# Optimization experiments

Hardware: AMD Instinct MI355X
Metric: run time of the kernel (lower is better)

The kernel has to match this reference:

```python
"""One layer of a chunk-causal hybrid streaming-encoder trunk (Griffin-style parallel gated branches).

Inputs:  x   (BATCH, SEQ, D_MODEL) float32 residual stream
         mem (BATCH, N_MEM, D_MODEL) float32 fixed memory tokens
         per-layer parameters stacked on a leading DEPTH axis.
Output:  (BATCH, SEQ, D_MODEL).

Per layer:
  h = RMSNorm(x)
  z = h @ W_in   (one combined projection; columns partitioned among GLA / Diff / memory-query heads)
  branch A: gated linear attention (GLA, chunked, forward recurrence, low-rank data-dependent decay)
  branch B: differential softmax attention, QK-norm, NoPE, block-causal chunk mask, 128-query blocks
  branch C: cross-attention from the frames into the 256 memory tokens (4 heads, QK-norm)
  each branch -> D_MODEL via its own projection; merged by per-channel sigmoid gates from h
  x = x + W_out(merged)
  x = x + SwiGLU(RMSNorm(x))
"""
import math
import jax, jax.numpy as jnp
from jax import lax

D_MODEL = 2048
BATCH = 2
SEQ = 4096
DEPTH = 1

CHUNK = 64
N_MEM = 256
BRANCH_WIDTH = D_MODEL // 2
N_BRANCH = 3
GLA_HEADS = 4
GLA_DK = (D_MODEL // 4) // GLA_HEADS
GLA_DV = BRANCH_WIDTH // GLA_HEADS
GLA_RANK = 16
GLA_GATE_NORM = 16.0
DIFF_HEADS = 4
DIFF_DV = BRANCH_WIDTH // DIFF_HEADS
DIFF_DH = DIFF_DV // 2
Q_BLOCK = 128
MEM_HEADS = 4
MEM_DH = BRANCH_WIDTH // MEM_HEADS
_FF_RAW = -(-8 * D_MODEL // 3)
D_FF = -(-_FF_RAW // 256) * 256

NORM_EPS = 1e-6
NEG_INF = -1e30

IN_SIZES = (
    GLA_HEADS * GLA_DK,
    GLA_HEADS * GLA_DK,
    GLA_HEADS * GLA_DV,
    GLA_HEADS * GLA_DV,
    GLA_RANK,
    DIFF_HEADS * 2 * DIFF_DH,
    DIFF_HEADS * 2 * DIFF_DH,
    DIFF_HEADS * DIFF_DV,
    MEM_HEADS * MEM_DH,
)


def rms_norm(x, g):
    xf = x.astype(jnp.float32)
    y = xf * lax.rsqrt(jnp.mean(xf * xf, axis=-1, keepdims=True) + NORM_EPS)
    return (y * g.astype(jnp.float32)).astype(x.dtype)


def split_cols(z, sizes):
    parts, start = [], 0
    for s in sizes:
        parts.append(z[..., start:start + s])
        start += s
    return parts


def gla_mixer(q, k, v, g, a_low, w_alpha_up, b_alpha, norm_g):
    """Gated linear attention: S_t = diag(alpha_t) S_{t-1} + k_t^T v_t, o_t = q_t S_t.
    q,k: (B,S,H*dk); v,g: (B,S,H*dv); a_low: (B,S,R). Returns (B,S,H*dv)."""
    B, S, _ = q.shape
    N = S // CHUNK
    f32 = jnp.float32
    log_a = jax.nn.log_sigmoid((a_low @ w_alpha_up + b_alpha).astype(f32)) / GLA_GATE_NORM

    def heads(t, d):
        return t.reshape(B, N, CHUNK, GLA_HEADS, d).transpose(0, 3, 1, 2, 4)

    qh = heads(q, GLA_DK).astype(f32) * (GLA_DK ** -0.5)
    kh = heads(k, GLA_DK).astype(f32)
    vh = heads(v, GLA_DV).astype(f32)
    bcum = jnp.cumsum(heads(log_a, GLA_DK), axis=3)
    b_last = bcum[:, :, :, -1:, :]
    q_dec = qh * jnp.exp(bcum)
    k_dec = kh * jnp.exp(-bcum)
    causal = jnp.tril(jnp.ones((CHUNK, CHUNK), dtype=bool))
    att = jnp.where(causal, jnp.einsum('bhnld,bhnmd->bhnlm', q_dec, k_dec), 0.0)
    o_intra = jnp.einsum('bhnlm,bhnmv->bhnlv', att, vh)
    k_tail = kh * jnp.exp(b_last - bcum)
    inc = jnp.einsum('bhnld,bhnlv->nbhdv', k_tail, vh)
    decay = jnp.exp(b_last[:, :, :, 0, :]).transpose(2, 0, 1, 3)

    def step(state, inp):
        dec, add = inp
        return dec[..., None] * state + add, state

    s0 = jnp.zeros((B, GLA_HEADS, GLA_DK, GLA_DV), f32)
    _, s_prev = lax.scan(step, s0, (decay, inc))
    o_inter = jnp.einsum('bhnld,nbhdv->bhnlv', q_dec, s_prev)
    o = (o_intra + o_inter).transpose(0, 2, 3, 1, 4).reshape(B, S, GLA_HEADS, GLA_DV)
    o = rms_norm(o, norm_g).reshape(B, S, GLA_HEADS * GLA_DV)
    return (o * jax.nn.silu(g.astype(f32))).astype(q.dtype)


def diff_mixer(q, k, v, qn_g, kn_g, lq1, lk1, lq2, lk2, subln_g, lam_init):
    """Differential attention (softmax(q1k1) - lambda softmax(q2k2)) V with block-causal chunk mask.
    q,k: (B,S,H*2*dh); v: (B,S,H*dv). Returns (B,S,H*dv)."""
    B, S, _ = q.shape
    f32 = jnp.float32
    qh = rms_norm(q.reshape(B, S, DIFF_HEADS, 2, DIFF_DH), qn_g).transpose(0, 2, 3, 1, 4)
    kh = rms_norm(k.reshape(B, S, DIFF_HEADS, 2, DIFF_DH), kn_g).transpose(0, 2, 3, 1, 4)
    vh = v.reshape(B, S, DIFF_HEADS, DIFF_DV).transpose(0, 2, 1, 3)
    lam = (jnp.exp(jnp.sum(lq1 * lk1).astype(f32)) - jnp.exp(jnp.sum(lq2 * lk2).astype(f32))
           + lam_init)
    nb = S // Q_BLOCK
    q_blocks = qh.reshape(B, DIFF_HEADS, 2, nb, Q_BLOCK, DIFF_DH).transpose(3, 0, 1, 2, 4, 5)
    k_chunk = jnp.arange(S) // CHUNK
    scale = DIFF_DH ** -0.5

    def one_block(args):
        qb, blk = args
        q_chunk = (blk * Q_BLOCK + jnp.arange(Q_BLOCK)) // CHUNK
        mask = k_chunk[None, :] <= q_chunk[:, None]
        s = jnp.einsum('bhjqd,bhjkd->bhjqk', qb, kh).astype(f32) * scale
        p = jax.nn.softmax(jnp.where(mask, s, NEG_INF), axis=-1)
        a = p[:, :, 0] - lam * p[:, :, 1]
        return jnp.einsum('bhqk,bhkv->bhqv', a.astype(vh.dtype), vh)

    o = lax.map(one_block, (q_blocks, jnp.arange(nb)))
    o = o.transpose(1, 0, 3, 2, 4).reshape(B, S, DIFF_HEADS, DIFF_DV)
    o = rms_norm(o, subln_g) * (1.0 - lam_init)
    return o.reshape(B, S, DIFF_HEADS * DIFF_DV)


def mem_cross_attention(q, mem_n, w_mem_kv, qn_g, kn_g):
    """Frames attend into the memory tokens. q: (B,S,H*dh); mem_n: (B,M,D). Returns (B,S,H*dh)."""
    B, S, _ = q.shape
    M = mem_n.shape[1]
    qh = rms_norm(q.reshape(B, S, MEM_HEADS, MEM_DH), qn_g)
    km, vm = jnp.split(mem_n @ w_mem_kv, 2, axis=-1)
    kh = rms_norm(km.reshape(B, M, MEM_HEADS, MEM_DH), kn_g)
    vh = vm.reshape(B, M, MEM_HEADS, MEM_DH)
    s = jnp.einsum('bshd,bmhd->bhsm', qh, kh).astype(jnp.float32) * (MEM_DH ** -0.5)
    p = jax.nn.softmax(s, axis=-1).astype(vh.dtype)
    o = jnp.einsum('bhsm,bmhd->bshd', p, vh)
    return o.reshape(B, S, MEM_HEADS * MEM_DH)


def setup_inputs(seed: int = 0) -> dict:
    key = jax.random.key(seed)
    ks = jax.random.split(key, 32)
    f32 = jnp.float32
    L = DEPTH
    d_in = sum(IN_SIZES)

    def nrm(k, shape, scale):
        return jax.random.normal(k, shape, f32) * scale

    def gain(k, shape):
        return 1.0 + 0.02 * jax.random.normal(k, shape, f32)

    return {
        "x": nrm(ks[0], (BATCH, SEQ, D_MODEL), 1.0),
        "mem": nrm(ks[1], (BATCH, N_MEM, D_MODEL), 1.0),
        "norm_mix_g": gain(ks[2], (L, D_MODEL)),
        "norm_mem_g": gain(ks[3], (L, D_MODEL)),
        "w_in": nrm(ks[4], (L, D_MODEL, d_in), D_MODEL ** -0.5),
        "gla_w_alpha_up": nrm(ks[5], (L, GLA_RANK, GLA_HEADS * GLA_DK), GLA_RANK ** -0.5),
        "gla_b_alpha": nrm(ks[6], (L, GLA_HEADS * GLA_DK), 0.1),
        "gla_norm_g": gain(ks[7], (L, GLA_DV)),
        "diff_q_norm_g": gain(ks[8], (L, DIFF_DH)),
        "diff_k_norm_g": gain(ks[9], (L, DIFF_DH)),
        "diff_lambda_q1": nrm(ks[10], (L, DIFF_DH), 0.1),
        "diff_lambda_k1": nrm(ks[11], (L, DIFF_DH), 0.1),
        "diff_lambda_q2": nrm(ks[12], (L, DIFF_DH), 0.1),
        "diff_lambda_k2": nrm(ks[13], (L, DIFF_DH), 0.1),
        "diff_subln_g": gain(ks[14], (L, DIFF_DV)),
        "mem_q_norm_g": gain(ks[15], (L, MEM_DH)),
        "mem_k_norm_g": gain(ks[16], (L, MEM_DH)),
        "w_mem_kv": nrm(ks[17], (L, D_MODEL, 2 * MEM_HEADS * MEM_DH), D_MODEL ** -0.5),
        "w_branch": nrm(ks[18], (L, N_BRANCH, BRANCH_WIDTH, D_MODEL), BRANCH_WIDTH ** -0.5),
        "w_gate": nrm(ks[19], (L, D_MODEL, N_BRANCH * D_MODEL), D_MODEL ** -0.5),
        "b_gate": nrm(ks[20], (L, N_BRANCH * D_MODEL), 0.02),
        "w_out": nrm(ks[21], (L, D_MODEL, D_MODEL), D_MODEL ** -0.5),
        "norm_ffn_g": gain(ks[22], (L, D_MODEL)),
        "w_ffn_in": nrm(ks[23], (L, D_MODEL, 2 * D_FF), D_MODEL ** -0.5),
        "w_ffn_down": nrm(ks[24], (L, D_FF, D_MODEL), D_FF ** -0.5),
    }


def reference(x, mem, norm_mix_g, norm_mem_g, w_in, gla_w_alpha_up, gla_b_alpha, gla_norm_g,
              diff_q_norm_g, diff_k_norm_g, diff_lambda_q1, diff_lambda_k1, diff_lambda_q2,
              diff_lambda_k2, diff_subln_g, mem_q_norm_g, mem_k_norm_g, w_mem_kv, w_branch,
              w_gate, b_gate, w_out, norm_ffn_g, w_ffn_in, w_ffn_down):
    B, S, D = x.shape
    for l in range(DEPTH):
        lam_init = 0.8 - 0.6 * math.exp(-0.3 * l)
        h = rms_norm(x, norm_mix_g[l])
        z = h @ w_in[l]
        (g_q, g_k, g_v, g_g, g_a, d_q, d_k, d_v, m_q) = split_cols(z, IN_SIZES)
        y_gla = gla_mixer(g_q, g_k, g_v, g_g, g_a, gla_w_alpha_up[l], gla_b_alpha[l], gla_norm_g[l])
        y_diff = diff_mixer(d_q, d_k, d_v, diff_q_norm_g[l], diff_k_norm_g[l],
                            diff_lambda_q1[l], diff_lambda_k1[l], diff_lambda_q2[l],
                            diff_lambda_k2[l], diff_subln_g[l], lam_init)
        y_mem = mem_cross_attention(m_q, rms_norm(mem, norm_mem_g[l]), w_mem_kv[l],
                                    mem_q_norm_g[l], mem_k_norm_g[l])
        y = jnp.stack([y_gla.astype(x.dtype), y_diff.astype(x.dtype), y_mem.astype(x.dtype)],
                      axis=2)
        proj = jnp.einsum('bsiw,iwd->bsid', y, w_branch[l])
        gates = jax.nn.sigmoid((h @ w_gate[l] + b_gate[l]).astype(jnp.float32))
        gates = gates.reshape(B, S, N_BRANCH, D).astype(proj.dtype)
        merged = jnp.sum(gates * proj, axis=2)
        x = x + (merged @ w_out[l]).astype(x.dtype)
        hf = rms_norm(x, norm_ffn_g[l])
        f_gate, f_up = jnp.split(hf @ w_ffn_in[l], 2, axis=-1)
        x = x + ((jax.nn.silu(f_gate) * f_up) @ w_ffn_down[l]).astype(x.dtype)
    return x
```

## Files before the change

kernel.hip:

```cpp
#include <hip/hip_runtime.h>
#include <cstdio>
#include <cstdint>

#ifndef MK_N_LAUNCHES
#define MK_N_LAUNCHES 1
#endif

#define WGM_P1 3
#define WGM_P3 3
#define WGM_P4 3
#define WGM_P5 3
#define WGM_P6 3
#define LAS __attribute__((address_space(3)))
#define GAS __attribute__((address_space(1)))
typedef unsigned short bf16;
typedef short bf16x8 __attribute__((ext_vector_type(8)));
typedef short s16x4 __attribute__((ext_vector_type(4)));
typedef float f32x2 __attribute__((ext_vector_type(2)));
typedef float f32x4 __attribute__((ext_vector_type(4)));
typedef float f32x16 __attribute__((ext_vector_type(16)));
typedef unsigned u32x2 __attribute__((ext_vector_type(2)));
typedef unsigned u32x4 __attribute__((ext_vector_type(4)));
typedef __bf16 bf16x2_t __attribute__((ext_vector_type(2)));
typedef GAS unsigned gu32;

constexpr int BATCH = 2, SEQ = 4096, DM = 2048, TOK = BATCH * SEQ;
constexpr int NMEM = 256, MEMROWS = BATCH * NMEM;
constexpr int DFF = 5632;
constexpr int NZ = 7680;
constexpr int NGT = 6144;
constexpr int N1 = NZ + NGT;
constexpr int ZQ_GLA = 0, ZK_GLA = 512, ZV_GLA = 1024, ZG_GLA = 2048, ZQ_DIFF = 3072, ZK_DIFF = 4096, ZV_DIFF = 5120, ZQ_MEM = 6144, ZA_GLA = 7168;
constexpr int WIN_LD = 7184;
constexpr float NORM_EPS = 1e-6f;
constexpr float LAM_INIT = 0.2f;
constexpr float LOG2E = 1.4426950408889634f;

constexpr size_t MiB = 1u << 20;
constexpr size_t WS_CTL = 0, CTL_ZERO_BYTES = 32768;
constexpr size_t WS_RINVX = 1 * MiB;
constexpr size_t WS_RINVM = WS_RINVX + 32768;
constexpr size_t WS_SC = WS_RINVM + 4096;
constexpr size_t WS_SS8 = WS_SC + 4096;
constexpr size_t WS_DEC = WS_SS8 + 262144;
static_assert(WS_DEC + 262144 <= 2 * MiB, "small region");
constexpr size_t WS_WOT = 2 * MiB;
constexpr size_t WS_WBT = 10 * MiB;
constexpr size_t WS_KVM = 22 * MiB;
constexpr size_t WS_RA = 24 * MiB;
constexpr size_t WS_W1T = WS_RA;
constexpr size_t WS_WG8 = WS_RA + 30 * MiB;
constexpr size_t WS_XQ = WS_RA + 42 * MiB;
constexpr size_t WS_YMEM = WS_RA + 44 * MiB;
constexpr size_t OUT_XB = 32 * MiB;
constexpr size_t WS_WKVT = WS_RA + 90 * MiB;
constexpr size_t WS_MEMB = WS_RA + 98 * MiB;
constexpr size_t WS_WFIT = WS_RA;
constexpr size_t WS_WFDT = WS_RA + 44 * MiB;
constexpr size_t WS_SB = WS_RA + 66 * MiB;
constexpr size_t WS_RZ = 128 * MiB;
constexpr size_t WS_Z = WS_RZ;
constexpr size_t WS_PART = WS_RZ;
constexpr size_t WS_MERGED = WS_RZ + 64 * MiB;
constexpr size_t WS_ACT = WS_RZ;
constexpr size_t WS_RG = 248 * MiB;
constexpr size_t WS_GATES = WS_RG;
constexpr size_t WS_X1B = WS_RG;
constexpr size_t WS_END = 344 * MiB;
constexpr int CW_TMO = 0, CW_BAR = 4096;

constexpr int RING_BYTES = 131072;
constexpr int LDS_BYTES = 163840;
constexpr int LDSCTL_OFF = LDS_BYTES - 1024, MISC_OFF = LDSCTL_OFF + 320;
constexpr int NWAVES = 8;

#define LDS_WAIT() asm volatile("s_waitcnt lgkmcnt(0)" ::: "memory")
#define VM_WAIT() asm volatile("s_waitcnt vmcnt(0)" ::: "memory")
#define RLX_AGENT __ATOMIC_RELAXED, __HIP_MEMORY_SCOPE_AGENT
__device__ __forceinline__ unsigned pk2(float lo, float hi) { f32x2 v = {lo, hi}; bf16x2_t b = __builtin_convertvector(v, bf16x2_t); return __builtin_bit_cast(unsigned, b); }
__device__ __forceinline__ float bflo(unsigned u) { return __uint_as_float(u << 16); }
__device__ __forceinline__ float bfhi(unsigned u) { return __uint_as_float(u & 0xffff0000u); }
__device__ __forceinline__ float bf1(bf16 v) { return __uint_as_float((unsigned)v << 16); }
__device__ __forceinline__ float fexp2(float x) { return __builtin_amdgcn_exp2f(x); }
__device__ __forceinline__ float fexp(float x) { return __builtin_amdgcn_exp2f(x * LOG2E); }
__device__ __forceinline__ float flog(float x) { return __builtin_amdgcn_logf(x) * 0.6931471805599453f; }
__device__ __forceinline__ float frcp(float x) { return __builtin_amdgcn_rcpf(x); }
__device__ __forceinline__ float frsq(float x) { return __builtin_amdgcn_rsqf(x); }
__device__ __forceinline__ float sigmoidf_(float x) { return frcp(1.0f + fexp(-x)); }
__device__ __forceinline__ float logsigmoidf_(float x) { return fminf(x, 0.f) - flog(1.0f + fexp(-fabsf(x))); }
__device__ __forceinline__ float wave_sum(float v) {
#pragma unroll
    for (int o = 1; o < 64; o <<= 1) v += __shfl_xor(v, o);
    return v;
}
__device__ __forceinline__ float wave_max(float v) {
#pragma unroll
    for (int o = 1; o < 64; o <<= 1) v = fmaxf(v, __shfl_xor(v, o));
    return v;
}
typedef short v4i16_t __attribute__((ext_vector_type(4)));
__device__ __forceinline__ s16x4 ldtr(LAS const unsigned char* p) { return __builtin_bit_cast(s16x4, __builtin_amdgcn_ds_read_tr16_b64_v4i16((LAS v4i16_t*)p)); }
__device__ __forceinline__ bf16x8 trfrag(LAS const unsigned char* p, int four_rows) {
    const s16x4 lo = ldtr(p), hi = ldtr(p + four_rows);
    return (bf16x8){lo[0], lo[1], lo[2], lo[3], hi[0], hi[1], hi[2], hi[3]};
}
__device__ __forceinline__ int crow(int r, int hi) { return (r & 3) + 8 * (r >> 2) + 4 * hi; }
#define MFMA32(a, b, c) __builtin_amdgcn_mfma_f32_32x32x16_bf16((a), (b), (c), 0, 0, 0)

namespace pg8 {
constexpr int BM = 256, BK = 64, HALF = 128, HTB = HALF * BK * 2, STAGE_BYTES = 8 * HTB, NXCD = 8, WGM = 8;
__host__ __device__ __forceinline__ int lds_byte(int r, int c) { const int st = (r >> 4) * 2 + (c >> 5), rr = r & 15, cc = c & 31, ob = rr * 64 + cc * 2; return st * 1024 + (ob ^ (((ob >> 9) & 1) << 5)); }
__host__ __device__ __forceinline__ void stage_rc(int b, int& R, int& C) { const int st = b / 1024, sb = b % 1024, swz = sb ^ (((sb >> 9) & 1) << 5); R = (st >> 1) * 16 + swz / 64; C = (st & 1) * 32 + (swz % 64) / 2; }
__host__ __device__ __forceinline__ int perm32(int rho) { const int n = rho >> 4, i = rho & 15; return 8 * (i >> 2) + 4 * n + (i & 3); }

struct Unit { int pm, pn, sub; };
struct TileMap {
    int nM, nN, nwg, wgm;
    __device__ __forceinline__ void init(int M, int N, int wgm_) { nM = M / BM; nN = N / BM; nwg = nM * nN; wgm = wgm_; }
    __device__ __forceinline__ void map(int L, int& pm, int& pn) const {
        int wgid = L; { const int q = nwg / NXCD, r = nwg % NXCD, xcd = wgid % NXCD, off = wgid / NXCD; wgid = (xcd < r ? xcd * (q + 1) : r * (q + 1) + (xcd - r) * q) + off; }
        const int nig = wgm * nN, gid = wgid / nig, fm = gid * wgm, gsz = (nM - fm) < wgm ? (nM - fm) : wgm;
        pm = fm + ((wgid % nig) % gsz); pn = (wgid % nig) / gsz;
    }
};
struct SchedPlain {
    TileMap tm; int G, c; const char* A; const char* B; size_t tstep;
    __device__ __forceinline__ bool next(int i, Unit& u) const { const long L = (long)i * G + c; if (L >= tm.nwg) return false; tm.map((int)L, u.pm, u.pn); u.sub = 0; return true; }
    __device__ __forceinline__ const char* aptr(const Unit& u) const { return A + (size_t)u.pm * tstep; }
    __device__ __forceinline__ const char* bptr(const Unit& u) const { return B + (size_t)u.pn * tstep; }
};
struct SchedP1 {
    TileMap tm; int G, c; const char* A; const char* B; const char* A2; const char* B2; size_t tstep;
    __device__ __forceinline__ bool next(int i, Unit& u) const {
        long L = (long)i * G + c; if (L < tm.nwg) { tm.map((int)L, u.pm, u.pn); u.sub = 0; return true; }
        L -= tm.nwg; if (L < 16) { u.pm = (int)(L & 1); u.pn = (int)(L >> 1); u.sub = 1; return true; } return false; }
    __device__ __forceinline__ const char* aptr(const Unit& u) const { return (u.sub ? A2 : A) + (size_t)u.pm * tstep; }
    __device__ __forceinline__ const char* bptr(const Unit& u) const { return (u.sub ? B2 : B) + (size_t)u.pn * tstep; }
};
struct SchedP3 {
    TileMap tm; int G, c; const char* A; const char* A2; const char* B; size_t tstep, astride, bstride;
    __device__ __forceinline__ bool next(int i, Unit& u) const { const int t = i / 3; const long L = (long)t * G + c; if (L >= tm.nwg) return false; tm.map((int)L, u.pm, u.pn); u.sub = i - 3 * t; return true; }
    __device__ __forceinline__ const char* aptr(const Unit& u) const { return (u.sub == 2 ? A2 : A + (size_t)u.sub * astride) + (size_t)u.pm * tstep; }
    __device__ __forceinline__ const char* bptr(const Unit& u) const { return B + (size_t)u.sub * bstride + (size_t)u.pn * tstep; }
};

typedef f32x4 Acc[2][2][4][2];

struct Epi1 {
    static constexpr bool PERM = true, AFTER_DRAIN = false;
    bf16* Z; bf16* GT; bf16* KVM; const float* rinvx; const float* rinvm; const float* b_alpha; const float* b_gate;
    __device__ __forceinline__ void operator()(const Acc& acc, const Unit& u, int wr, int wc, int fr, int fq) const {
        const int row0 = u.pm * BM + wr * 64 + fr; const int colt = u.pn * BM + wc * 32 + 8 * fq;
        int kind; bf16* base; int ld; const float* bias = nullptr; const float* rv = rinvx;
        if (u.sub) { kind = 0; base = KVM + colt; ld = 2048; rv = rinvm; }
        else if (u.pn < 28) { kind = 0; base = Z + colt; ld = NZ; }
        else if (u.pn < 30) { kind = 1; base = Z + colt; ld = NZ; bias = b_alpha + (colt - ZA_GLA); }
        else { kind = 2; base = GT + (colt - NZ); ld = NGT; bias = b_gate + (colt - NZ); }
        f32x4 bv[2][2];
#pragma unroll
        for (int bj = 0; bj < 2; ++bj)
#pragma unroll
            for (int n = 0; n < 2; ++n) bv[bj][n] = bias ? *(const f32x4*)(bias + bj * HALF + 4 * n) : (f32x4){0.f, 0.f, 0.f, 0.f};
        float rsv[2][4];
#pragma unroll
        for (int ai = 0; ai < 2; ++ai)
#pragma unroll
            for (int m = 0; m < 4; ++m) rsv[ai][m] = rv[row0 + ai * HALF + m * 16];
#pragma unroll
        for (int ai = 0; ai < 2; ++ai)
#pragma unroll
            for (int m = 0; m < 4; ++m) { const int row = row0 + ai * HALF + m * 16; const float rs = rsv[ai][m]; bf16* rowp = base + (size_t)row * ld;
#pragma unroll
                for (int bj = 0; bj < 2; ++bj) { f32x4 v0 = acc[ai][bj][m][0] * rs + bv[bj][0], v1 = acc[ai][bj][m][1] * rs + bv[bj][1];
                    if (kind == 1) {
#pragma unroll
                        for (int e = 0; e < 4; ++e) { v0[e] = logsigmoidf_(v0[e]) * 0.0625f; v1[e] = logsigmoidf_(v1[e]) * 0.0625f; } }
                    else if (kind == 2) {
#pragma unroll
                        for (int e = 0; e < 4; ++e) { v0[e] = sigmoidf_(v0[e]); v1[e] = sigmoidf_(v1[e]); } }
                    u32x4 w; w.x = pk2(v0[0], v0[1]); w.y = pk2(v0[2], v0[3]); w.z = pk2(v1[0], v1[1]); w.w = pk2(v1[2], v1[3]);
                    *(u32x4*)(rowp + bj * HALF) = w; } }
    }
};
struct EpiG {
    static constexpr bool PERM = true, AFTER_DRAIN = false;
    unsigned char* GT; const float* rinvx; const float* b_gate;
    __device__ __forceinline__ void operator()(const Acc& acc, const Unit& u, int wr, int wc, int fr, int fq) const {
        const int row0 = u.pm * BM + wr * 64 + fr; const int colt = u.pn * BM + wc * 32 + 8 * fq;
        f32x4 bv[2][2];
#pragma unroll
        for (int bj = 0; bj < 2; ++bj)
#pragma unroll
            for (int n = 0; n < 2; ++n) bv[bj][n] = *(const f32x4*)(b_gate + colt + bj * HALF + 4 * n);
        float rsv[2][4];
#pragma unroll
        for (int ai = 0; ai < 2; ++ai)
#pragma unroll
            for (int m = 0; m < 4; ++m) rsv[ai][m] = rinvx[row0 + ai * HALF + m * 16] * (1.0f / 512.0f);
#pragma unroll
        for (int ai = 0; ai < 2; ++ai)
#pragma unroll
            for (int m = 0; m < 4; ++m) { const int row = row0 + ai * HALF + m * 16; const float rs = rsv[ai][m]; unsigned char* rowp = GT + (size_t)row * NGT + colt;
#pragma unroll
                for (int bj = 0; bj < 2; ++bj) { f32x4 v0 = acc[ai][bj][m][0] * rs + bv[bj][0], v1 = acc[ai][bj][m][1] * rs + bv[bj][1];
                    unsigned q0[4], q1[4];
#pragma unroll
                    for (int e = 0; e < 4; ++e) { q0[e] = (unsigned)(sigmoidf_(v0[e]) * 255.0f + 0.5f); q1[e] = (unsigned)(sigmoidf_(v1[e]) * 255.0f + 0.5f); }
                    u32x2 w; w.x = q0[0] | (q0[1] << 8) | (q0[2] << 16) | (q0[3] << 24); w.y = q1[0] | (q1[1] << 8) | (q1[2] << 16) | (q1[3] << 24);
                    *(u32x2*)(rowp + bj * HALF) = w; } }
    }
};
struct Epi3 {
    static constexpr bool PERM = true, AFTER_DRAIN = false;
    const unsigned char* GT; bf16* MERGED;
    __device__ __forceinline__ void operator()(const Acc& acc, const Unit& u, int wr, int wc, int fr, int fq) const {
        const int row0 = u.pm * BM + wr * 64 + fr; const int col0 = u.pn * BM + wc * 32 + 8 * fq;
#pragma unroll
        for (int ai = 0; ai < 2; ++ai) {
            u32x2 g[4][2]; u32x4 p[4][2];
#pragma unroll
            for (int m = 0; m < 4; ++m)
#pragma unroll
                for (int bj = 0; bj < 2; ++bj) { const int row = row0 + ai * HALF + m * 16, col = col0 + bj * HALF;
                    g[m][bj] = *(const u32x2*)(GT + (size_t)row * NGT + u.sub * DM + col);
                    if (u.sub > 0) p[m][bj] = *(const u32x4*)(MERGED + (size_t)row * DM + col); else p[m][bj] = (u32x4){0u, 0u, 0u, 0u}; }
#pragma unroll
            for (int m = 0; m < 4; ++m)
#pragma unroll
                for (int bj = 0; bj < 2; ++bj) { const int row = row0 + ai * HALF + m * 16, col = col0 + bj * HALF; const u32x2 gg = g[m][bj]; const u32x4 pp = p[m][bj];
                    const f32x4 a0 = acc[ai][bj][m][0] * (1.0f / 255.0f), a1 = acc[ai][bj][m][1] * (1.0f / 255.0f);
                    u32x4 w;
                    w.x = pk2(a0[0] * (float)(gg.x & 0xffu) + bflo(pp.x), a0[1] * (float)((gg.x >> 8) & 0xffu) + bfhi(pp.x)); w.y = pk2(a0[2] * (float)((gg.x >> 16) & 0xffu) + bflo(pp.y), a0[3] * (float)(gg.x >> 24) + bfhi(pp.y));
                    w.z = pk2(a1[0] * (float)(gg.y & 0xffu) + bflo(pp.z), a1[1] * (float)((gg.y >> 8) & 0xffu) + bfhi(pp.z)); w.w = pk2(a1[2] * (float)((gg.y >> 16) & 0xffu) + bflo(pp.w), a1[3] * (float)(gg.y >> 24) + bfhi(pp.w));
                    *(u32x4*)(MERGED + (size_t)row * DM + col) = w; }
            asm volatile("" ::: "memory");
        }
    }
};
struct Epi4 {
    static constexpr bool PERM = true, AFTER_DRAIN = true;
    const bf16* X; bf16* X1B; float* SS8;
    __device__ __forceinline__ void fused(Acc& acc, const Unit& u, int wr, int wc, int fr, int fq, LAS unsigned char* lds, int wid, int lane) const {
        LAS float* P = (LAS float*)lds;
        const int row0 = u.pm * BM + wr * 64 + fr; const int col0 = u.pn * BM + wc * 32 + 8 * fq;
#pragma unroll
        for (int ai = 0; ai < 2; ++ai)
#pragma unroll
            for (int mp = 0; mp < 2; ++mp) {
                u32x4 xr[2][2];
#pragma unroll
                for (int mm = 0; mm < 2; ++mm)
#pragma unroll
                    for (int bj = 0; bj < 2; ++bj) { const size_t off = (size_t)(row0 + ai * HALF + (2 * mp + mm) * 16) * DM + col0 + bj * HALF; xr[mm][bj] = *(const u32x4*)(X + off); }
#pragma unroll
                for (int mm = 0; mm < 2; ++mm) { const int m = 2 * mp + mm; float s = 0.f;
#pragma unroll
                    for (int bj = 0; bj < 2; ++bj) { const size_t off = (size_t)(row0 + ai * HALF + m * 16) * DM + col0 + bj * HALF;
                        const u32x4 x = xr[mm][bj];
                        const f32x4 v0 = acc[ai][bj][m][0] + (f32x4){bflo(x.x), bfhi(x.x), bflo(x.y), bfhi(x.y)}, v1 = acc[ai][bj][m][1] + (f32x4){bflo(x.z), bfhi(x.z), bflo(x.w), bfhi(x.w)};
                        u32x4 w; w.x = pk2(v0[0], v0[1]); w.y = pk2(v0[2], v0[3]); w.z = pk2(v1[0], v1[1]); w.w = pk2(v1[2], v1[3]); *(u32x4*)(X1B + off) = w;
                        s += (v0[0] * v0[0] + v0[1] * v0[1]) + (v0[2] * v0[2] + v0[3] * v0[3]) + (v1[0] * v1[0] + v1[1] * v1[1]) + (v1[2] * v1[2] + v1[3] * v1[3]); }
                    s += __shfl_xor(s, 16); s += __shfl_xor(s, 32);
                    if (fq == 0) P[(ai * HALF + wr * 64 + m * 16 + fr) * 4 + wc] = s; }
                asm volatile("" ::: "memory");
            }
        LDS_WAIT(); __builtin_amdgcn_s_barrier(); asm volatile("" ::: "memory");
        const int t = wid * 64 + lane;
        if (t < 256) { const float s = (P[t * 4 + 0] + P[t * 4 + 1]) + (P[t * 4 + 2] + P[t * 4 + 3]); SS8[(size_t)(u.pm * BM + t) * 8 + u.pn] = s; }
    }
};
struct Epi5 {
    static constexpr bool PERM = true, AFTER_DRAIN = false;
    const float* SS8; bf16* ACT;
    __device__ __forceinline__ void operator()(const Acc& acc, const Unit& u, int wr, int wc, int fr, int fq) const {
        const int row0 = u.pm * BM + wr * 64 + fr; const int col0 = u.pn * HALF + wc * 32 + 8 * fq;
        float rsv[2][4];
#pragma unroll
        for (int ai = 0; ai < 2; ++ai)
#pragma unroll
            for (int m = 0; m < 4; ++m) { const int row = row0 + ai * HALF + m * 16;
                const f32x4 s0 = *(const f32x4*)(SS8 + (size_t)row * 8), s1 = *(const f32x4*)(SS8 + (size_t)row * 8 + 4);
                const float ss = ((s0[0] + s0[1]) + (s0[2] + s0[3])) + ((s1[0] + s1[1]) + (s1[2] + s1[3]));
                rsv[ai][m] = frsq(ss * (1.0f / DM) + NORM_EPS); }
#pragma unroll
        for (int ai = 0; ai < 2; ++ai)
#pragma unroll
            for (int m = 0; m < 4; ++m) { const int row = row0 + ai * HALF + m * 16; const float rs = rsv[ai][m];
                float o[8];
#pragma unroll
                for (int n = 0; n < 2; ++n)
#pragma unroll
                    for (int e = 0; e < 4; ++e) { const float g = acc[ai][0][m][n][e] * rs, up = acc[ai][1][m][n][e] * rs; o[4 * n + e] = g * sigmoidf_(g) * up; }
                u32x4 w; w.x = pk2(o[0], o[1]); w.y = pk2(o[2], o[3]); w.z = pk2(o[4], o[5]); w.w = pk2(o[6], o[7]);
                *(u32x4*)(ACT + (size_t)row * DFF + col0) = w; }
    }
};
struct Epi6 {
    static constexpr bool PERM = true, AFTER_DRAIN = false;
    const bf16* X1B; float* OUT;
    __device__ __forceinline__ void operator()(const Acc& acc, const Unit& u, int wr, int wc, int fr, int fq) const {
        const int row0 = u.pm * BM + wr * 64 + fr; const int col0 = u.pn * BM + wc * 32 + 8 * fq;
#pragma unroll
        for (int ai = 0; ai < 2; ++ai) {
            u32x4 xr[4][2];
#pragma unroll
            for (int m = 0; m < 4; ++m)
#pragma unroll
                for (int bj = 0; bj < 2; ++bj) xr[m][bj] = *(const u32x4*)(X1B + (size_t)(row0 + ai * HALF + m * 16) * DM + col0 + bj * HALF);
#pragma unroll
            for (int m = 0; m < 4; ++m)
#pragma unroll
                for (int bj = 0; bj < 2; ++bj) { float* p = OUT + (size_t)(row0 + ai * HALF + m * 16) * DM + col0 + bj * HALF; const u32x4 x = xr[m][bj];
                    *(f32x4*)p = (f32x4){bflo(x.x), bfhi(x.x), bflo(x.y), bfhi(x.y)} + acc[ai][bj][m][0]; *(f32x4*)(p + 4) = (f32x4){bflo(x.z), bfhi(x.z), bflo(x.w), bfhi(x.w)} + acc[ai][bj][m][1]; }
            asm volatile("" ::: "memory");
        }
    }
};

template <class Epi, class Sched, bool ALIGN_EPI, bool SP2>
__device__ __forceinline__ void gemm_phase(LAS unsigned char* lds, const int K, const Sched& S, const Epi& E) {
    const int tid = threadIdx.x, wid = __builtin_amdgcn_readfirstlane(tid >> 6), lane = tid & 63, wr = wid >> 2, wc = wid & 3, fr = lane & 15, fq = lane >> 4;
    const int nt = K / BK;
    unsigned voffA[2], voffB[2];
#pragma unroll
    for (int i = 0; i < 2; ++i) { int R, C; stage_rc(tid * 16 + i * 8192, R, C); const int Rb = Epi::PERM ? ((R & ~31) + perm32(R & 31)) : R;
        voffA[i] = (unsigned)(R * K + C) * 2u; voffB[i] = (unsigned)(Rb * K + C) * 2u; }
    const size_t kstep = (size_t)(BK * 2);
    const size_t hstep = (size_t)HALF * K * 2;
    const unsigned ldsw = (unsigned)wid * 1024u;
    const int aoff = lds_byte(wr * 64 + fr, fq * 8), boff = lds_byte(wc * 32 + fr, fq * 8);
#define PG8_SA(b, h) (((b) * 2 + (h)) * HTB)
#define PG8_SB(b, h) ((4 + (b) * 2 + (h)) * HTB)
#define PG8_STAGE(bufoff, gbase, voff) do { _Pragma("unroll") for (int _i = 0; _i < 2; ++_i) \
        __builtin_amdgcn_global_load_lds((const unsigned*)((const char*)(gbase) + (voff)[_i]), (LAS unsigned*)(lds + (bufoff) + ldsw + _i * 8192), 16, 0, 0); } while (0)
#define PG8_LDA(dst, b, h) do { _Pragma("unroll") for (int m = 0; m < 4; ++m) _Pragma("unroll") for (int k = 0; k < 2; ++k) dst[m][k] = *(const LAS bf16x8*)(lds + PG8_SA(b, h) + aoff + m * 2048 + k * 1024); } while (0)
#define PG8_LDB(dst, b, h) do { _Pragma("unroll") for (int n = 0; n < 2; ++n) _Pragma("unroll") for (int k = 0; k < 2; ++k) dst[n][k] = *(const LAS bf16x8*)(lds + PG8_SB(b, h) + boff + n * 2048 + k * 1024); } while (0)
#define PG8_MMA(ai, bj, At, Bt) do { __builtin_amdgcn_s_setprio(1); _Pragma("unroll") for (int m = 0; m < 4; ++m) _Pragma("unroll") for (int n = 0; n < 2; ++n) _Pragma("unroll") for (int k = 0; k < 2; ++k) \
        acc[ai][bj][m][n] = __builtin_amdgcn_mfma_f32_16x16x32_bf16(Bt[n][k], At[m][k], acc[ai][bj][m][n], 0, 0, 0); __builtin_amdgcn_s_setprio(0); } while (0)
#define PG8_WAIT_V(n) asm volatile("s_waitcnt vmcnt(" #n ")" ::: "memory")
#define PG8_WAIT_L(n) asm volatile("s_waitcnt lgkmcnt(" #n ")" ::: "memory")
#define PG8_BAR __builtin_amdgcn_s_barrier()
#define PG8_SCHED __builtin_amdgcn_sched_barrier(0)
    Unit cur, nxt; int ui = 0;
    if (!S.next(0, cur)) return;
    Acc acc;
#pragma unroll
    for (int a = 0; a < 2; ++a)
#pragma unroll
        for (int b = 0; b < 2; ++b)
#pragma unroll
            for (int m = 0; m < 4; ++m)
#pragma unroll
                for (int n = 0; n < 2; ++n) acc[a][b][m][n] = (f32x4){0.f, 0.f, 0.f, 0.f};
    bf16x8 At[4][2], B0[2][2], B1[2][2];
    const char* cA = S.aptr(cur); const char* cB = S.bptr(cur);
    if constexpr (SP2) {
        PG8_STAGE(PG8_SB(0, 0), cB, voffB); PG8_STAGE(PG8_SB(0, 1), cB + hstep, voffB); PG8_STAGE(PG8_SA(0, 0), cA, voffA); PG8_STAGE(PG8_SA(0, 1), cA + hstep, voffA);
        if (wr == 1) PG8_BAR;
        PG8_WAIT_V(2); PG8_BAR;
        PG8_STAGE(PG8_SB(1, 0), cB + kstep, voffB); PG8_STAGE(PG8_SA(1, 0), cA + kstep, voffA); PG8_STAGE(PG8_SB(1, 1), cB + hstep + kstep, voffB);
        PG8_WAIT_V(6); PG8_BAR;
    } else {
        PG8_STAGE(PG8_SB(0, 0), cB, voffB); PG8_STAGE(PG8_SA(0, 0), cA, voffA); PG8_STAGE(PG8_SB(0, 1), cB + hstep, voffB); PG8_STAGE(PG8_SA(0, 1), cA + hstep, voffA);
        if (wr == 1) PG8_BAR;
        PG8_WAIT_V(4); PG8_BAR;
        PG8_STAGE(PG8_SB(1, 0), cB + kstep, voffB); PG8_STAGE(PG8_SA(1, 0), cA + kstep, voffA); PG8_STAGE(PG8_SB(1, 1), cB + hstep + kstep, voffB);
        PG8_WAIT_V(6); PG8_BAR;
    }
    for (;;) {
        const bool has_next = S.next(ui + 1, nxt);
        const char* nA = has_next ? S.aptr(nxt) : cA; const char* nB = has_next ? S.bptr(nxt) : cB;
        for (int t = 0; t < nt; t += 2) {
            const bool last = (t == nt - 2);
            const char* a1 = cA + (size_t)(t + 1) * kstep;
            const char* a2 = last ? nA : cA + (size_t)(t + 2) * kstep; const char* b2 = last ? nB : cB + (size_t)(t + 2) * kstep;
            const char* a3 = a2 + kstep; const char* b3 = b2 + kstep;
            if constexpr (SP2) {
            PG8_LDB(B0, 0, 0); PG8_LDB(B1, 0, 1); PG8_SCHED; PG8_LDA(At, 0, 0); PG8_STAGE(PG8_SA(1, 1), a1 + hstep, voffA);
            PG8_WAIT_V(8); PG8_WAIT_L(0); PG8_BAR; PG8_MMA(0, 0, At, B0); PG8_MMA(0, 1, At, B1); PG8_BAR; PG8_SCHED;
            PG8_LDA(At, 0, 1); PG8_STAGE(PG8_SB(0, 0), b2, voffB); PG8_STAGE(PG8_SB(0, 1), b2 + hstep, voffB); PG8_STAGE(PG8_SA(0, 0), a2, voffA);
            PG8_WAIT_V(8); PG8_WAIT_L(0); PG8_BAR; PG8_MMA(1, 0, At, B0); PG8_MMA(1, 1, At, B1); PG8_BAR; PG8_SCHED;
            PG8_LDB(B0, 1, 0); PG8_LDB(B1, 1, 1); PG8_SCHED; PG8_LDA(At, 1, 0); PG8_STAGE(PG8_SA(0, 1), a2 + hstep, voffA);
            PG8_WAIT_V(8); PG8_WAIT_L(0); PG8_BAR; PG8_MMA(0, 0, At, B0); PG8_MMA(0, 1, At, B1); PG8_BAR; PG8_SCHED;
            PG8_LDA(At, 1, 1); PG8_STAGE(PG8_SB(1, 0), b3, voffB); PG8_STAGE(PG8_SB(1, 1), b3 + hstep, voffB); PG8_STAGE(PG8_SA(1, 0), a3, voffA);
            PG8_WAIT_V(8); PG8_WAIT_L(0); PG8_BAR; PG8_MMA(1, 0, At, B0); PG8_MMA(1, 1, At, B1); PG8_BAR; PG8_SCHED;
            } else {
            PG8_LDB(B0, 0, 0); PG8_SCHED; PG8_LDA(At, 0, 0); PG8_STAGE(PG8_SA(1, 1), a1 + hstep, voffA);
            PG8_WAIT_L(8); PG8_BAR; PG8_WAIT_L(0); PG8_MMA(0, 0, At, B0); PG8_BAR; PG8_SCHED;
            PG8_LDB(B1, 0, 1); PG8_STAGE(PG8_SB(0, 0), b2, voffB);
            PG8_BAR; PG8_WAIT_L(0); PG8_MMA(0, 1, At, B1); PG8_BAR;
            PG8_LDA(At, 0, 1); PG8_STAGE(PG8_SA(0, 0), a2, voffA);
            PG8_BAR; PG8_WAIT_L(0); PG8_MMA(1, 0, At, B0); PG8_BAR; PG8_SCHED;
            PG8_STAGE(PG8_SB(0, 1), b2 + hstep, voffB);
            PG8_WAIT_V(6); PG8_BAR; PG8_MMA(1, 1, At, B1); PG8_BAR;
            PG8_LDB(B0, 1, 0); PG8_SCHED; PG8_LDA(At, 1, 0); PG8_STAGE(PG8_SA(0, 1), a2 + hstep, voffA);
            PG8_WAIT_L(8); PG8_BAR; PG8_WAIT_L(0); PG8_MMA(0, 0, At, B0); PG8_BAR; PG8_SCHED;
            PG8_LDB(B1, 1, 1); PG8_STAGE(PG8_SB(1, 0), b3, voffB);
            PG8_BAR; PG8_WAIT_L(0); PG8_MMA(0, 1, At, B1); PG8_BAR;
            PG8_LDA(At, 1, 1); PG8_STAGE(PG8_SA(1, 0), a3, voffA);
            PG8_BAR; PG8_WAIT_L(0); PG8_MMA(1, 0, At, B0); PG8_BAR; PG8_SCHED;
            PG8_STAGE(PG8_SB(1, 1), b3 + hstep, voffB);
            PG8_WAIT_V(6); PG8_BAR; PG8_MMA(1, 1, At, B1); PG8_BAR;
            }
        }
        if constexpr (ALIGN_EPI) { if (wr == 0) PG8_BAR; }
        if constexpr (!Epi::AFTER_DRAIN) { E(acc, cur, wr, wc, fr, fq); }
        if (!has_next) break;
#pragma unroll
        for (int a = 0; a < 2; ++a)
#pragma unroll
            for (int b = 0; b < 2; ++b)
#pragma unroll
                for (int m = 0; m < 4; ++m)
#pragma unroll
                    for (int n = 0; n < 2; ++n) acc[a][b][m][n] = (f32x4){0.f, 0.f, 0.f, 0.f};
        cur = nxt; cA = nA; cB = nB; ++ui;
        if constexpr (ALIGN_EPI) { if (wr == 1) PG8_BAR; }
    }
    PG8_WAIT_V(0);
    if constexpr (!ALIGN_EPI) { if (wr == 0) PG8_BAR; }
    PG8_BAR;
    if constexpr (Epi::AFTER_DRAIN) { E.fused(acc, cur, wr, wc, fr, fq, lds, wid, lane); }
#undef PG8_SA
#undef PG8_SB
#undef PG8_STAGE
#undef PG8_LDA
#undef PG8_LDB
#undef PG8_MMA
#undef PG8_WAIT_V
#undef PG8_WAIT_L
#undef PG8_BAR
#undef PG8_SCHED
}
typedef int v8i_t __attribute__((ext_vector_type(8)));
typedef int v4i_t __attribute__((ext_vector_type(4)));
template <class Epi, class Sched, bool ALIGN_EPI, bool SP2>
__device__ __forceinline__ void gemm_phase8(LAS unsigned char* lds, const int K, const Sched& S, const Epi& E) {
    const int tid = threadIdx.x, wid = __builtin_amdgcn_readfirstlane(tid >> 6), lane = tid & 63, wr = wid >> 2, wc = wid & 3, fr = lane & 15, fq = lane >> 4;
    const int nt = K / BK;
    unsigned voffA[2], voffB[2];
#pragma unroll
    for (int i = 0; i < 2; ++i) { int R, C; stage_rc(tid * 16 + i * 8192, R, C); const int Rb = Epi::PERM ? ((R & ~31) + perm32(R & 31)) : R;
        voffA[i] = (unsigned)(R * K + C) * 2u; voffB[i] = (unsigned)(Rb * K + C) * 2u; }
    const size_t kstep = (size_t)(BK * 2);
    const size_t hstep = (size_t)HALF * K * 2;
    const unsigned ldsw = (unsigned)wid * 1024u;
    const int aoff = lds_byte(wr * 64 + fr, fq * 16), boff = lds_byte(wc * 32 + fr, fq * 16);
#define PG8_SA(b, h) (((b) * 2 + (h)) * HTB)
#define PG8_SB(b, h) ((4 + (b) * 2 + (h)) * HTB)
#define PG8_STAGE(bufoff, gbase, voff) do { _Pragma("unroll") for (int _i = 0; _i < 2; ++_i) \
        __builtin_amdgcn_global_load_lds((const unsigned*)((const char*)(gbase) + (voff)[_i]), (LAS unsigned*)(lds + (bufoff) + ldsw + _i * 8192), 16, 0, 0); } while (0)
#define PG8_LD32(p) __builtin_shufflevector(*(const LAS v4i_t*)(p), *(const LAS v4i_t*)((p) + 16), 0, 1, 2, 3, 4, 5, 6, 7)
#define PG8_LDA(dst, b, h) do { _Pragma("unroll") for (int m = 0; m < 4; ++m) dst[m] = PG8_LD32(lds + PG8_SA(b, h) + aoff + m * 2048); } while (0)
#define PG8_LDB(dst, b, h) do { _Pragma("unroll") for (int n = 0; n < 2; ++n) dst[n] = PG8_LD32(lds + PG8_SB(b, h) + boff + n * 2048); } while (0)
#define PG8_MMA(ai, bj, At, Bt) do { __builtin_amdgcn_s_setprio(1); _Pragma("unroll") for (int m = 0; m < 4; ++m) _Pragma("unroll") for (int n = 0; n < 2; ++n) \
        asm volatile("v_mfma_scale_f32_16x16x128_f8f6f4 %0, %1, %2, %0, %3, %3 op_sel_hi:[0,0,0]" : "+v"(acc[ai][bj][m][n]) : "v"(Bt[n]), "v"(At[m]), "v"(mxscale)); __builtin_amdgcn_s_setprio(0); } while (0)
#define PG8_WAIT_V(n) asm volatile("s_waitcnt vmcnt(" #n ")" ::: "memory")
#define PG8_WAIT_L(n) asm volatile("s_waitcnt lgkmcnt(" #n ")" ::: "memory")
#define PG8_BAR __builtin_amdgcn_s_barrier()
#define PG8_SCHED __builtin_amdgcn_sched_barrier(0)
    Unit cur, nxt; int ui = 0;
    if (!S.next(0, cur)) return;
    Acc acc;
#pragma unroll
    for (int a = 0; a < 2; ++a)
#pragma unroll
        for (int b = 0; b < 2; ++b)
#pragma unroll
            for (int m = 0; m < 4; ++m)
#pragma unroll
                for (int n = 0; n < 2; ++n) acc[a][b][m][n] = (f32x4){0.f, 0.f, 0.f, 0.f};
    v8i_t At[4], B0[2], B1[2]; int mxscale = 0x7f7f7f7f; asm volatile("" : "+v"(mxscale));
    const char* cA = S.aptr(cur); const char* cB = S.bptr(cur);
    if constexpr (SP2) {
        PG8_STAGE(PG8_SB(0, 0), cB, voffB); PG8_STAGE(PG8_SB(0, 1), cB + hstep, voffB); PG8_STAGE(PG8_SA(0, 0), cA, voffA); PG8_STAGE(PG8_SA(0, 1), cA + hstep, voffA);
        if (wr == 1) PG8_BAR;
        PG8_WAIT_V(2); PG8_BAR;
        PG8_STAGE(PG8_SB(1, 0), cB + kstep, voffB); PG8_STAGE(PG8_SA(1, 0), cA + kstep, voffA); PG8_STAGE(PG8_SB(1, 1), cB + hstep + kstep, voffB);
        PG8_WAIT_V(6); PG8_BAR;
    } else {
        PG8_STAGE(PG8_SB(0, 0), cB, voffB); PG8_STAGE(PG8_SA(0, 0), cA, voffA); PG8_STAGE(PG8_SB(0, 1), cB + hstep, voffB); PG8_STAGE(PG8_SA(0, 1), cA + hstep, voffA);
        if (wr == 1) PG8_BAR;
        PG8_WAIT_V(4); PG8_BAR;
        PG8_STAGE(PG8_SB(1, 0), cB + kstep, voffB); PG8_STAGE(PG8_SA(1, 0), cA + kstep, voffA); PG8_STAGE(PG8_SB(1, 1), cB + hstep + kstep, voffB);
        PG8_WAIT_V(6); PG8_BAR;
    }
    for (;;) {
        const bool has_next = S.next(ui + 1, nxt);
        const char* nA = has_next ? S.aptr(nxt) : cA; const char* nB = has_next ? S.bptr(nxt) : cB;
        for (int t = 0; t < nt; t += 2) {
            const bool last = (t == nt - 2);
            const char* a1 = cA + (size_t)(t + 1) * kstep;
            const char* a2 = last ? nA : cA + (size_t)(t + 2) * kstep; const char* b2 = last ? nB : cB + (size_t)(t + 2) * kstep;
            const char* a3 = a2 + kstep; const char* b3 = b2 + kstep;
            if constexpr (SP2) {
            PG8_LDB(B0, 0, 0); PG8_LDB(B1, 0, 1); PG8_SCHED; PG8_LDA(At, 0, 0); PG8_STAGE(PG8_SA(1, 1), a1 + hstep, voffA);
            PG8_WAIT_V(8); PG8_WAIT_L(0); PG8_BAR; PG8_MMA(0, 0, At, B0); PG8_MMA(0, 1, At, B1); PG8_BAR; PG8_SCHED;
            PG8_LDA(At, 0, 1); PG8_STAGE(PG8_SB(0, 0), b2, voffB); PG8_STAGE(PG8_SB(0, 1), b2 + hstep, voffB); PG8_STAGE(PG8_SA(0, 0), a2, voffA);
            PG8_WAIT_V(8); PG8_WAIT_L(0); PG8_BAR; PG8_MMA(1, 0, At, B0); PG8_MMA(1, 1, At, B1); PG8_BAR; PG8_SCHED;
            PG8_LDB(B0, 1, 0); PG8_LDB(B1, 1, 1); PG8_SCHED; PG8_LDA(At, 1, 0); PG8_STAGE(PG8_SA(0, 1), a2 + hstep, voffA);
            PG8_WAIT_V(8); PG8_WAIT_L(0); PG8_BAR; PG8_MMA(0, 0, At, B0); PG8_MMA(0, 1, At, B1); PG8_BAR; PG8_SCHED;
            PG8_LDA(At, 1, 1); PG8_STAGE(PG8_SB(1, 0), b3, voffB); PG8_STAGE(PG8_SB(1, 1), b3 + hstep, voffB); PG8_STAGE(PG8_SA(1, 0), a3, voffA);
            PG8_WAIT_V(8); PG8_WAIT_L(0); PG8_BAR; PG8_MMA(1, 0, At, B0); PG8_MMA(1, 1, At, B1); PG8_BAR; PG8_SCHED;
            } else {
            PG8_LDB(B0, 0, 0); PG8_SCHED; PG8_LDA(At, 0, 0); PG8_STAGE(PG8_SA(1, 1), a1 + hstep, voffA);
            PG8_WAIT_L(8); PG8_BAR; PG8_WAIT_L(0); PG8_MMA(0, 0, At, B0); PG8_BAR; PG8_SCHED;
            PG8_LDB(B1, 0, 1); PG8_STAGE(PG8_SB(0, 0), b2, voffB);
            PG8_BAR; PG8_WAIT_L(0); PG8_MMA(0, 1, At, B1); PG8_BAR;
            PG8_LDA(At, 0, 1); PG8_STAGE(PG8_SA(0, 0), a2, voffA);
            PG8_BAR; PG8_WAIT_L(0); PG8_MMA(1, 0, At, B0); PG8_BAR; PG8_SCHED;
            PG8_STAGE(PG8_SB(0, 1), b2 + hstep, voffB);
            PG8_WAIT_V(6); PG8_BAR; PG8_MMA(1, 1, At, B1); PG8_BAR;
            PG8_LDB(B0, 1, 0); PG8_SCHED; PG8_LDA(At, 1, 0); PG8_STAGE(PG8_SA(0, 1), a2 + hstep, voffA);
            PG8_WAIT_L(8); PG8_BAR; PG8_WAIT_L(0); PG8_MMA(0, 0, At, B0); PG8_BAR; PG8_SCHED;
            PG8_LDB(B1, 1, 1); PG8_STAGE(PG8_SB(1, 0), b3, voffB);
            PG8_BAR; PG8_WAIT_L(0); PG8_MMA(0, 1, At, B1); PG8_BAR;
            PG8_LDA(At, 1, 1); PG8_STAGE(PG8_SA(1, 0), a3, voffA);
            PG8_BAR; PG8_WAIT_L(0); PG8_MMA(1, 0, At, B0); PG8_BAR; PG8_SCHED;
            PG8_STAGE(PG8_SB(1, 1), b3 + hstep, voffB);
            PG8_WAIT_V(6); PG8_BAR; PG8_MMA(1, 1, At, B1); PG8_BAR;
            }
        }
        if constexpr (ALIGN_EPI) { if (wr == 0) PG8_BAR; }
        asm volatile("s_nop 15\n\ts_nop 7" ::: "memory");
        if constexpr (!Epi::AFTER_DRAIN) { E(acc, cur, wr, wc, fr, fq); }
        if (!has_next) break;
#pragma unroll
        for (int a = 0; a < 2; ++a)
#pragma unroll
            for (int b = 0; b < 2; ++b)
#pragma unroll
                for (int m = 0; m < 4; ++m)
#pragma unroll
                    for (int n = 0; n < 2; ++n) acc[a][b][m][n] = (f32x4){0.f, 0.f, 0.f, 0.f};
        cur = nxt; cA = nA; cB = nB; ++ui;
        if constexpr (ALIGN_EPI) { if (wr == 1) PG8_BAR; }
    }
    PG8_WAIT_V(0);
    if constexpr (!ALIGN_EPI) { if (wr == 0) PG8_BAR; }
    PG8_BAR;
    if constexpr (Epi::AFTER_DRAIN) { E.fused(acc, cur, wr, wc, fr, fq, lds, wid, lane); }
#undef PG8_SA
#undef PG8_SB
#undef PG8_STAGE
#undef PG8_LDA
#undef PG8_LDB
#undef PG8_MMA
#undef PG8_LD32
#undef PG8_WAIT_V
#undef PG8_WAIT_L
#undef PG8_BAR
#undef PG8_SCHED
}
}

#define XB_TMO      128
#define XB_XCNT(j)  (256  + 64 * (j))
#define XB_XSUB(j)  (1280 + 64 * (j))
#define XB_XGEN(j)  (2304 + 64 * (j))
#define XB_TOP      3328
#define XB_TOPGEN   3392
#define XCD_BAR_WORDS 3456
#define XB_SPIN_CAP (1u << 20)
__device__ __forceinline__ unsigned xb_ld(unsigned* p)              { return __hip_atomic_load(p, __ATOMIC_RELAXED, __HIP_MEMORY_SCOPE_AGENT); }
__device__ __forceinline__ unsigned xb_add(unsigned* p, unsigned v) { return __hip_atomic_fetch_add(p, v, __ATOMIC_RELAXED, __HIP_MEMORY_SCOPE_AGENT); }
__device__ __forceinline__ unsigned xb_xcc_id() { return (unsigned)__builtin_amdgcn_s_getreg((3 << 11) | 20) & 0xFu; }
#define XB_SPIN(cond, bar) do { unsigned _sp = 0; while (cond) { __builtin_amdgcn_s_sleep(1); \
    if ((++_sp & 255u) == 0u) { if (xb_ld(&(bar)[XB_TMO])) break; if (_sp > XB_SPIN_CAP) { atomicAdd(&(bar)[XB_TMO], 1u); break; } } } } while (0)
struct XcdBarrier { unsigned* bar; unsigned x; volatile LAS unsigned* st; };
__device__ __forceinline__ XcdBarrier xcd_barrier_post(unsigned* bar, volatile LAS unsigned* st) {
    XcdBarrier b; b.bar = bar; b.x = xb_xcc_id(); b.st = st;
    if (threadIdx.x == 0) (void)xb_add(&bar[XB_XCNT(b.x)], 1u);
    return b;
}
__device__ __forceinline__ void xcd_barrier_complete(unsigned* bar, unsigned x, unsigned& nloc, unsigned& nx) {
    const unsigned G = gridDim.x * gridDim.y * gridDim.z;
    unsigned sum, cnt, mine, sp = 0u;
    for (;;) {
        sum = 0u; cnt = 0u; mine = 0u;
#pragma unroll
        for (unsigned j = 0; j < 16; ++j) { const unsigned c = xb_ld(&bar[XB_XCNT(j)]); sum += c; cnt += (c > 0u) ? 1u : 0u; mine = (j == x) ? c : mine; }
        if (sum == G) break;
        __builtin_amdgcn_s_sleep(1);
        if ((++sp & 255u) == 0u) { if (xb_ld(&bar[XB_TMO])) break; if (sp > XB_SPIN_CAP) { atomicAdd(&bar[XB_TMO], 1u); break; } }
    }
    nloc = mine > 0u ? mine : 1u; nx = cnt > 0u ? cnt : 1u;
}
__device__ __forceinline__ void xcd_barrier(const XcdBarrier& b) {
    asm volatile("s_waitcnt vmcnt(0)" ::: "memory");
    __syncthreads();
    if (threadIdx.x == 0) {
        unsigned* bar = b.bar;
        __builtin_amdgcn_s_waitcnt(0);
        unsigned nloc = b.st[0], nx = b.st[1];
        if (nloc == 0u) { xcd_barrier_complete(bar, b.x, nloc, nx); b.st[0] = nloc; b.st[1] = nx; }
        const unsigned old = xb_add(&bar[XB_XSUB(b.x)], 1u);
        const unsigned gen = old / nloc;
        if (old + 1u == (gen + 1u) * nloc) {
            __builtin_amdgcn_fence(__ATOMIC_RELEASE, "agent");
            asm volatile("s_waitcnt vmcnt(0)" ::: "memory");
            const unsigned og = xb_add(&bar[XB_TOP], 1u);
            const unsigned tg = og / nx;
            if (og + 1u == (tg + 1u) * nx) xb_add(&bar[XB_TOPGEN], 1u);
            else XB_SPIN(xb_ld(&bar[XB_TOPGEN]) == tg, bar);
            __builtin_amdgcn_fence(__ATOMIC_ACQUIRE, "agent");
            xb_add(&bar[XB_XGEN(b.x)], 1u);
            asm volatile("s_waitcnt vmcnt(0)" ::: "memory");
        } else {
            XB_SPIN(xb_ld(&bar[XB_XGEN(b.x)]) == gen, bar);
            __builtin_amdgcn_fence(__ATOMIC_ACQUIRE, "agent");
            asm volatile("s_waitcnt vmcnt(0)" ::: "memory");
        }
    }
    __syncthreads();
}

struct Frame {
    LAS unsigned char* lds;
    int tid, lane, wave, vcu, G;
    const float* in[25]; float* out; unsigned char* ws;
};
#define WSP(T, off) ((T*)(F.ws + (off)))
#define XBP ((bf16*)((unsigned char*)F.out + OUT_XB))

struct TrItem { const float* src; const float* gain; bf16* dst; int ldw, K, f8; };
__device__ __forceinline__ unsigned pk4_fp8(float a, float b, float c, float d) { int p = 0; p = __builtin_amdgcn_cvt_pk_fp8_f32(a, b, p, false); p = __builtin_amdgcn_cvt_pk_fp8_f32(c, d, p, true); return (unsigned)p; }
__device__ __forceinline__ void tr_load(f32x4 (&v)[8], const TrItem& t, int lane) {
    const float* p = t.src + (size_t)(8 * (lane & 7)) * t.ldw + 4 * (lane >> 3);
#pragma unroll
    for (int j = 0; j < 8; ++j) v[j] = __builtin_nontemporal_load((const f32x4*)(p + (size_t)j * t.ldw));
}
__device__ __forceinline__ void tr_store(const f32x4 (&v)[8], const TrItem& t, int lane) {
    float g[8];
    if (t.gain) { const f32x4 g0 = *(const f32x4*)(t.gain + 8 * (lane & 7)), g1 = *(const f32x4*)(t.gain + 8 * (lane & 7) + 4);
        g[0] = g0[0]; g[1] = g0[1]; g[2] = g0[2]; g[3] = g0[3]; g[4] = g1[0]; g[5] = g1[1]; g[6] = g1[2]; g[7] = g1[3]; }
    else {
#pragma unroll
        for (int j = 0; j < 8; ++j) g[j] = 1.0f; }
    if (t.f8) {
        unsigned char* d8 = (unsigned char*)t.dst + (size_t)(4 * (lane >> 3)) * t.K + 8 * (lane & 7);
#pragma unroll
        for (int i = 0; i < 4; ++i) { u32x2 o; o.x = pk4_fp8(v[0][i] * g[0] * 64.f, v[1][i] * g[1] * 64.f, v[2][i] * g[2] * 64.f, v[3][i] * g[3] * 64.f);
            o.y = pk4_fp8(v[4][i] * g[4] * 64.f, v[5][i] * g[5] * 64.f, v[6][i] * g[6] * 64.f, v[7][i] * g[7] * 64.f);
            *(GAS u32x2*)(d8 + (size_t)i * t.K) = o; }
        return; }
    bf16* d = t.dst + (size_t)(4 * (lane >> 3)) * t.K + 8 * (lane & 7);
#pragma unroll
    for (int i = 0; i < 4; ++i) { u32x4 o; o.x = pk2(v[0][i] * g[0], v[1][i] * g[1]); o.y = pk2(v[2][i] * g[2], v[3][i] * g[3]); o.z = pk2(v[4][i] * g[4], v[5][i] * g[5]); o.w = pk2(v[6][i] * g[6], v[7][i] * g[7]);
        *(GAS u32x4*)(d + (size_t)i * t.K) = o; }
}
__device__ __forceinline__ void tr_alpha(const float* win, const float* wup, const float* gain, bf16* dst, int k0, int n0, int lane) {
    const int lk = lane & 7, ln = lane >> 3;
    f32x4 wu[16];
#pragma unroll
    for (int r = 0; r < 16; ++r) wu[r] = *(const f32x4*)(wup + r * 512 + n0 + 4 * ln);
    f32x4 v[8];
#pragma unroll
    for (int j = 0; j < 8; ++j) { const float* a = win + (size_t)(k0 + 8 * lk + j) * WIN_LD + 3072; f32x4 acc = {0.f, 0.f, 0.f, 0.f};
#pragma unroll
        for (int r4 = 0; r4 < 4; ++r4) { const f32x4 av = *(const f32x4*)(a + 4 * r4); acc += wu[4 * r4] * av[0] + wu[4 * r4 + 1] * av[1] + wu[4 * r4 + 2] * av[2] + wu[4 * r4 + 3] * av[3]; }
        v[j] = acc; }
    TrItem t; t.f8 = 0; t.src = nullptr; t.gain = gain + k0; t.dst = dst + (size_t)n0 * DM + k0; t.ldw = 0; t.K = DM;
    tr_store(v, t, lane);
}
__device__ __forceinline__ void row_to_bf16(const float* xrow, bf16* orow, float* rinv, int lane, unsigned* qrow = nullptr) {
    const GAS f32x4* xr = (const GAS f32x4*)xrow + lane;
    f32x4 v[8]; float s = 0.f;
#pragma unroll
    for (int j = 0; j < 8; ++j) { v[j] = __builtin_nontemporal_load(xr + 64 * j); s += (v[j].x * v[j].x + v[j].y * v[j].y) + (v[j].z * v[j].z + v[j].w * v[j].w); }
    s = wave_sum(s);
    if (lane == 0) *rinv = 1.0f / sqrtf(s * (1.0f / DM) + NORM_EPS);
    GAS u32x2* o8 = (GAS u32x2*)orow + lane;
#pragma unroll
    for (int j = 0; j < 8; ++j) { u32x2 w; w.x = pk2(v[j].x, v[j].y); w.y = pk2(v[j].z, v[j].w); o8[64 * j] = w; }
    if (qrow) {
#pragma unroll
        for (int j = 0; j < 8; ++j) ((GAS unsigned*)qrow)[lane + 64 * j] = pk4_fp8(v[j].x * 8.f, v[j].y * 8.f, v[j].z * 8.f, v[j].w * 8.f); }
}

__device__ __forceinline__ TrItem p0_item(Frame& F, int r) {
    constexpr int I_A = 32 * 96, I_B = 32 * 128, I_G = 32 * 192;
    const float* w_in = F.in[4]; const float* g_mix = F.in[2]; bf16* W1T = WSP(bf16, WS_W1T);
    TrItem t; t.f8 = 0;
    if (r < I_A) { const int kb = r / 96, nb = r % 96; t.src = w_in + (size_t)(64 * kb) * WIN_LD + 32 * nb; t.ldw = WIN_LD; t.gain = g_mix + 64 * kb; t.dst = W1T + (size_t)(32 * nb) * DM + 64 * kb; t.K = DM; return t; } r -= I_A;
    if (r < I_B) { const int kb = r / 128, nb = r % 128; t.src = w_in + (size_t)(64 * kb) * WIN_LD + 3088 + 32 * nb; t.ldw = WIN_LD; t.gain = g_mix + 64 * kb; t.dst = W1T + (size_t)(3072 + 32 * nb) * DM + 64 * kb; t.K = DM; return t; } r -= I_B;
    if (r < I_G) { const int kb = r / 192, nb = r % 192; t.src = F.in[19] + (size_t)(64 * kb) * NGT + 32 * nb; t.ldw = NGT; t.gain = g_mix + 64 * kb; t.dst = (bf16*)(F.ws + WS_WG8 + (size_t)(32 * nb) * DM + 64 * kb); t.K = DM; t.f8 = 1; return t; } r -= I_G;
    { const int kb = r / 64, nb = r % 64; t.src = F.in[17] + (size_t)(64 * kb) * 2048 + 32 * nb; t.ldw = 2048; t.gain = F.in[3] + 64 * kb; t.dst = WSP(bf16, WS_WKVT) + (size_t)(32 * nb) * DM + 64 * kb; t.K = DM; return t; }
}
__device__ __forceinline__ TrItem p1t_item(Frame& F, int r) {
    constexpr int I_BR = 3 * 16 * 64;
    TrItem t; t.f8 = 0;
    if (r < I_BR) { const int br = r / 1024, q = r % 1024, kb = q / 64, nb = q % 64;
        t.src = F.in[18] + (size_t)br * 1024 * 2048 + (size_t)(64 * kb) * 2048 + 32 * nb; t.ldw = 2048; t.gain = nullptr; t.dst = WSP(bf16, WS_WBT) + (size_t)br * 2048 * 1024 + (size_t)(32 * nb) * 1024 + 64 * kb; t.K = 1024; return t; } r -= I_BR;
    { const int kb = r / 64, nb = r % 64; t.src = F.in[21] + (size_t)(64 * kb) * 2048 + 32 * nb; t.ldw = 2048; t.gain = nullptr; t.dst = WSP(bf16, WS_WOT) + (size_t)(32 * nb) * DM + 64 * kb; t.K = DM; return t; }
}
__device__ __forceinline__ TrItem p2_item(Frame& F, int r) {
    TrItem t; t.f8 = 0;
    { const int kb = r / 352, nb = r % 352; const int j0 = 32 * nb; const int drow = (j0 < DFF) ? (256 * (j0 / 128) + (j0 % 128)) : (256 * ((j0 - DFF) / 128) + 128 + ((j0 - DFF) % 128));
        t.src = F.in[23] + (size_t)(64 * kb) * (2 * DFF) + j0; t.ldw = 2 * DFF; t.gain = F.in[22] + 64 * kb; t.dst = WSP(bf16, WS_WFIT) + (size_t)drow * DM + 64 * kb; t.K = DM; return t; }
}
__device__ __forceinline__ TrItem p5t_item(Frame& F, int r) {
    TrItem t; t.f8 = 0;
    { const int kb = r / 64, nb = r % 64; t.src = F.in[24] + (size_t)(64 * kb) * DM + 32 * nb; t.ldw = DM; t.gain = nullptr; t.dst = WSP(bf16, WS_WFDT) + (size_t)(32 * nb) * DFF + 64 * kb; t.K = DFF; return t; }
}
#define TR_RUN(DECODE, NITEMS) do { \
    for (int it = gw; it < (NITEMS); it += 4 * NGW) { const int it2 = it + NGW, it3 = it + 2 * NGW, it4 = it + 3 * NGW; const bool two = it2 < (NITEMS), three = it3 < (NITEMS), four = it4 < (NITEMS); \
        const TrItem ta = DECODE(F, it); const TrItem tb = DECODE(F, two ? it2 : it); const TrItem tc = DECODE(F, three ? it3 : it); const TrItem td = DECODE(F, four ? it4 : it); \
        f32x4 va[8], vb[8], vc[8], vd[8]; tr_load(va, ta, F.lane); if (two) tr_load(vb, tb, F.lane); if (three) tr_load(vc, tc, F.lane); if (four) tr_load(vd, td, F.lane); \
        tr_store(va, ta, F.lane); if (two) tr_store(vb, tb, F.lane); if (three) tr_store(vc, tc, F.lane); if (four) tr_store(vd, td, F.lane); } } while (0)

__device__ __forceinline__ void p0_prologue(Frame& F) {
    const int gw = F.vcu * NWAVES + F.wave, NGW = F.G * NWAVES;
    constexpr int NITEMS = 32 * 96 + 32 * 128 + 32 * 192 + 32 * 64;
    TR_RUN(p0_item, NITEMS);
    for (int it = gw; it < 32 * 16; it += NGW) { const int kb = it / 16, nb = it % 16; tr_alpha(F.in[4], F.in[5], F.in[2], WSP(bf16, WS_W1T) + (size_t)ZA_GLA * DM, 64 * kb, 32 * nb, F.lane); }
    for (int m = gw; m < TOK; m += NGW) row_to_bf16(F.in[0] + (size_t)m * DM, XBP + (size_t)m * DM, WSP(float, WS_RINVX) + m, F.lane, (unsigned*)(F.ws + WS_XQ + (size_t)m * DM));
    for (int m = gw; m < MEMROWS; m += NGW) row_to_bf16(F.in[1] + (size_t)m * DM, WSP(bf16, WS_MEMB) + (size_t)m * DM, WSP(float, WS_RINVM) + m, F.lane);
    if (gw == 0) {
        const int l = F.lane;
        float d1 = F.in[10][l] * F.in[11][l] + F.in[10][l + 64] * F.in[11][l + 64];
        float d2 = F.in[12][l] * F.in[13][l] + F.in[12][l + 64] * F.in[13][l + 64];
        d1 = wave_sum(d1); d2 = wave_sum(d2);
        const float gq = wave_max(fmaxf(fabsf(F.in[8][l]), fabsf(F.in[8][l + 64]))), gk = wave_max(fmaxf(fabsf(F.in[9][l]), fabsf(F.in[9][l + 64])));
        const float mq = wave_max(fmaxf(fmaxf(fabsf(F.in[15][l]), fabsf(F.in[15][l + 64])), fmaxf(fabsf(F.in[15][l + 128]), fabsf(F.in[15][l + 192]))));
        const float mk = wave_max(fmaxf(fmaxf(fabsf(F.in[16][l]), fabsf(F.in[16][l + 64])), fmaxf(fabsf(F.in[16][l + 128]), fabsf(F.in[16][l + 192]))));
        if (l == 0) { float* sc = WSP(float, WS_SC); sc[0] = expf(d1) - expf(d2) + LAM_INIT; sc[1] = 11.313708499f * gq * gk * LOG2E; sc[2] = 16.0f * mq * mk * LOG2E; }
    }
}
__device__ __forceinline__ void p2_convert(Frame& F) {
    const int gw = F.vcu * NWAVES + F.wave, NGW = F.G * NWAVES;
    TR_RUN(p2_item, 32 * 352);
}
template <int DH>
__device__ __forceinline__ void knorm8(bf16* base  , size_t ld, const float* gain, int lane) {
    constexpr int NCH = DH / 64;
    bf16* p = base + (size_t)(lane >> 3) * ld + (lane & 7) * 8;
    u32x4 v[NCH]; float ss = 0.f;
#pragma unroll
    for (int i = 0; i < NCH; ++i) { v[i] = *(const u32x4*)(p + 64 * i);
        const float a0 = bflo(v[i].x), a1 = bfhi(v[i].x), a2 = bflo(v[i].y), a3 = bfhi(v[i].y), a4 = bflo(v[i].z), a5 = bfhi(v[i].z), a6 = bflo(v[i].w), a7 = bfhi(v[i].w);
        ss += (a0 * a0 + a1 * a1) + (a2 * a2 + a3 * a3) + (a4 * a4 + a5 * a5) + (a6 * a6 + a7 * a7); }
    ss += __shfl_xor(ss, 1); ss += __shfl_xor(ss, 2); ss += __shfl_xor(ss, 4);
    const float rn = frsq(ss * (1.0f / DH) + NORM_EPS);
#pragma unroll
    for (int i = 0; i < NCH; ++i) { const float* g = gain + ((lane & 7) + 8 * i) * 8; const f32x4 g0 = *(const f32x4*)g, g1 = *(const f32x4*)(g + 4);
        u32x4 w;
        w.x = pk2(bflo(v[i].x) * rn * g0[0], bfhi(v[i].x) * rn * g0[1]); w.y = pk2(bflo(v[i].y) * rn * g0[2], bfhi(v[i].y) * rn * g0[3]);
        w.z = pk2(bflo(v[i].z) * rn * g1[0], bfhi(v[i].z) * rn * g1[1]); w.w = pk2(bflo(v[i].w) * rn * g1[2], bfhi(v[i].w) * rn * g1[3]);
        *(u32x4*)(p + 64 * i) = w; }
}

__device__ __forceinline__ void p1_tail_convert(Frame& F, int first, int nw) {
    const int gw = ((int)blockIdx.x - first) * NWAVES + F.wave, NGW = nw * NWAVES;
    TR_RUN(p1t_item, 3 * 16 * 64 + 32 * 64);
}
__device__ __forceinline__ void p5_tail_convert(Frame& F, int first, int nw) {
    const int gw = ((int)blockIdx.x - first) * NWAVES + F.wave, NGW = nw * NWAVES;
    TR_RUN(p5t_item, 88 * 64);
}

constexpr int BG_NH = 2 * 32 * 352;
template <bool V> struct BoolT { static constexpr bool value = V; };
struct BgConv { const float* src; const float* gain; bf16* dst; int h, step; };
__device__ __forceinline__ void bg_load(const BgConv& B, f32x4 (&v)[4], f32x4& gv, int lane) {
    const int hh = (B.h < BG_NH) ? B.h : BG_NH - 1;
    const int r = hh >> 1, half = hh & 1, kb = r / 352, nb = r % 352;
    const float* p = B.src + (size_t)(64 * kb + 4 * half + 8 * (lane & 7)) * (2 * DFF) + 32 * nb + 4 * (lane >> 3);
#pragma unroll
    for (int j = 0; j < 4; ++j) v[j] = __builtin_nontemporal_load((const f32x4*)(p + (size_t)j * (2 * DFF)));
    gv = *(const f32x4*)(B.gain + 64 * kb + 4 * half + 8 * (lane & 7));
}
__device__ __forceinline__ void bg_store(const BgConv& B, const f32x4 (&v)[4], const f32x4& gv, int lane) {
    const int r = B.h >> 1, half = B.h & 1, kb = r / 352, nb = r % 352; const int j0 = 32 * nb;
    const int drow = (j0 < DFF) ? (256 * (j0 / 128) + (j0 % 128)) : (256 * ((j0 - DFF) / 128) + 128 + ((j0 - DFF) % 128));
    bf16* d = B.dst + (size_t)(drow + 4 * (lane >> 3)) * DM + 64 * kb + 4 * half + 8 * (lane & 7);
#pragma unroll
    for (int i = 0; i < 4; ++i) { u32x2 o; o.x = pk2(v[0][i] * gv[0], v[1][i] * gv[1]); o.y = pk2(v[2][i] * gv[2], v[3][i] * gv[3]); *(GAS u32x2*)(d + (size_t)i * DM) = o; }
}

constexpr int AT_K = 0, AT_V = 34816, AT_P = AT_V + 36864, AT_G = AT_P + 18432, AT_L = AT_G + 2048, AT_R = AT_L + 1024, AT_END = AT_R + 1024;
static_assert(AT_END <= RING_BYTES, "attention LDS");
constexpr int VST = 576, PST = 144;

__device__ __forceinline__ void tile_load(u32x4 (&r)[4], const bf16* base, int ld, int tid) {
    const bf16* p = base + (size_t)(tid >> 3) * ld + (tid & 7) * 8;
#pragma unroll
    for (int i = 0; i < 4; ++i) r[i] = *(const u32x4*)(p + 64 * i);
}
__device__ __forceinline__ void tile_store_raw(const u32x4 (&r)[4], LAS unsigned char* buf, int tid) {
#pragma unroll
    for (int i = 0; i < 4; ++i) *(LAS u32x4*)(buf + (tid >> 3) * VST + ((tid & 7) + 8 * i) * 16) = r[i];
}
template <int DH, int NCOMP>
__device__ __forceinline__ void tile_store_norm(const u32x4 (&r)[4], LAS unsigned char* buf, const LAS float* gain, float scale, int tid) {
    constexpr int KST = DH * 2 + 16, CPR = DH / 8;
    float ss[2] = {0.f, 0.f};
#pragma unroll
    for (int i = 0; i < 4; ++i) { const int c = (NCOMP == 2) ? (i >> 1) : 0;
        const float a0 = bflo(r[i].x), a1 = bfhi(r[i].x), a2 = bflo(r[i].y), a3 = bfhi(r[i].y), a4 = bflo(r[i].z), a5 = bfhi(r[i].z), a6 = bflo(r[i].w), a7 = bfhi(r[i].w);
        ss[c] += (a0 * a0 + a1 * a1) + (a2 * a2 + a3 * a3) + (a4 * a4 + a5 * a5) + (a6 * a6 + a7 * a7); }
#pragma unroll
    for (int c = 0; c < NCOMP; ++c) { ss[c] += __shfl_xor(ss[c], 1); ss[c] += __shfl_xor(ss[c], 2); ss[c] += __shfl_xor(ss[c], 4); ss[c] = frsq(ss[c] * (1.0f / DH) + NORM_EPS) * scale; }
#pragma unroll
    for (int i = 0; i < 4; ++i) { const int c = (NCOMP == 2) ? (i >> 1) : 0; const int chunk = (tid & 7) + 8 * i, dch = chunk % CPR; const float rn = ss[c];
        const f32x4 g0 = *(const LAS f32x4*)(gain + dch * 8), g1 = *(const LAS f32x4*)(gain + dch * 8 + 4);
        u32x4 w;
        w.x = pk2(bflo(r[i].x) * rn * g0[0], bfhi(r[i].x) * rn * g0[1]); w.y = pk2(bflo(r[i].y) * rn * g0[2], bfhi(r[i].y) * rn * g0[3]);
        w.z = pk2(bflo(r[i].z) * rn * g1[0], bfhi(r[i].z) * rn * g1[1]); w.w = pk2(bflo(r[i].w) * rn * g1[2], bfhi(r[i].w) * rn * g1[3]);
        *(LAS u32x4*)(buf + ((tid >> 3) * NCOMP + c) * KST + dch * 16) = w; }
}

template <int DH, int NCOMP>
__device__ __forceinline__ void tile_store_k(const u32x4 (&r)[4], LAS unsigned char* buf, int tid) {
    constexpr int KST = DH * 2 + 16, CPR = DH / 8;
#pragma unroll
    for (int i = 0; i < 4; ++i) { const int c = (NCOMP == 2) ? (i >> 1) : 0; const int chunk = (tid & 7) + 8 * i, dch = chunk % CPR;
        *(LAS u32x4*)(buf + ((tid >> 3) * NCOMP + c) * KST + dch * 16) = r[i]; }
}
template <int DH, int NCOMP, int NRB>
struct AttnUnit {
    static constexpr int NDV = 8 / NRB, DVW = 256 / NDV, NBLK = DVW / 32, KS = DH / 16, KST = DH * 2 + 16;
    const bf16* Q; int ldq; const bf16* K; int ldk; const bf16* V; int ldv; int ntiles; const float* qg; float m2;
    template <bool BG = false>
    __device__ __forceinline__ void run(LAS unsigned char* lds, f32x16 (&O)[NCOMP][NBLK], BgConv* bg = nullptr) const {
        int tid = threadIdx.x; asm volatile("" : "+v"(tid));
        const int lane = tid & 63, wid = __builtin_amdgcn_readfirstlane(tid >> 6), r = lane & 31, h = lane >> 5;
        const int kh = wid & 1, compA = (wid >> 1) % NCOMP, rbA = wid / (2 * NCOMP);
        const int dvp = wid % NDV, rbB = wid / NDV;
        const int b16 = (lane >> 4) & 1, q4 = (lane & 15) >> 2, p4 = lane & 3;
        LAS unsigned char* kbuf = lds + AT_K; LAS unsigned char* vbuf = lds + AT_V; LAS unsigned char* pbuf = lds + AT_P;
        LAS float* gq = (LAS float*)(lds + AT_G); LAS float* lbuf = (LAS float*)(lds + AT_L);
        if (tid < DH) gq[tid] = qg[tid];
        __syncthreads();
        bf16x8 qf[KS];
        const float qscale = ((DH == 128) ? 0.08838834764831845f : 0.0625f) * LOG2E;
#pragma unroll
        for (int pass = 0; pass < NRB / 2; ++pass) {
            u32x4 qr[4]; tile_load(qr, Q + (size_t)(64 * pass) * ldq, ldq, tid);
            tile_store_norm<DH, NCOMP>(qr, kbuf, gq, qscale, tid);
            __syncthreads();
            if (rbA / 2 == pass) {
#pragma unroll
                for (int s = 0; s < KS; ++s) qf[s] = *(const LAS bf16x8*)(kbuf + ((32 * (rbA & 1) + r) * NCOMP + compA) * KST + (16 * s + 8 * h) * 2);
            }
            __syncthreads();
        }
        u32x4 kreg[4], vreg[4];
        tile_load(kreg, K, ldk, tid); tile_load(vreg, V, ldv, tid);
        tile_store_k<DH, NCOMP>(kreg, kbuf, tid);
#pragma unroll
        for (int c = 0; c < NCOMP; ++c)
#pragma unroll
            for (int b = 0; b < NBLK; ++b)
#pragma unroll
                for (int i = 0; i < 16; ++i) O[c][b][i] = 0.f;
        float lsum = 0.f;
        f32x4 bgv[4], bgg;
        __syncthreads();
        auto body = [&](const int t, auto moret, auto bgt) {
            constexpr bool more = decltype(moret)::value, BGI = decltype(bgt)::value;
            if (more) tile_load(kreg, K + (size_t)(64 * (t + 1)) * ldk, ldk, tid);
            f32x16 st;
#pragma unroll
            for (int i = 0; i < 16; ++i) st[i] = 0.f;
            if (DH == 128) {
                bf16x8 kfa[KS];
#pragma unroll
                for (int s = 0; s < KS; ++s) kfa[s] = *(const LAS bf16x8*)(kbuf + ((32 * kh + r) * NCOMP + compA) * KST + (16 * s + 8 * h) * 2);
                asm volatile("" ::: "memory");
                tile_store_raw(vreg, vbuf, tid);
#pragma unroll
                for (int s = 0; s < KS; ++s) st = MFMA32(kfa[s], qf[s], st);
            } else {
            tile_store_raw(vreg, vbuf, tid);
#pragma unroll
            for (int s = 0; s < KS; ++s) { const bf16x8 kf = *(const LAS bf16x8*)(kbuf + ((32 * kh + r) * NCOMP + compA) * KST + (16 * s + 8 * h) * 2); st = MFMA32(kf, qf[s], st);
                if ((s & 3) == 3) asm volatile("" ::: "memory"); }
            }
            float pe[16];
#pragma unroll
            for (int i = 0; i < 16; ++i) { pe[i] = fexp2(st[i] - m2); lsum += pe[i]; }
#pragma unroll
            for (int g = 0; g < 4; ++g) { u32x2 w; w.x = pk2(pe[4 * g], pe[4 * g + 1]); w.y = pk2(pe[4 * g + 2], pe[4 * g + 3]);
                *(LAS u32x2*)(pbuf + ((compA * NRB + rbA) * 32 + r) * PST + (32 * kh + 8 * g + 4 * h) * 2) = w; }
            __syncthreads();
            if (more) tile_load(vreg, V + (size_t)(64 * (t + 1)) * ldv, ldv, tid);
#pragma unroll
            for (int s = 0; s < 4; ++s) {
                bf16x8 pf[NCOMP];
#pragma unroll
                for (int c = 0; c < NCOMP; ++c) pf[c] = *(const LAS bf16x8*)(pbuf + ((c * NRB + rbB) * 32 + r) * PST + (16 * s + 8 * h) * 2);
#pragma unroll
                for (int b = 0; b < NBLK; ++b) {
                    const bf16x8 vf = trfrag(vbuf + (16 * s + 8 * h + q4) * VST + (DVW * dvp + 32 * b + 16 * b16 + 4 * p4) * 2, 4 * VST);
#pragma unroll
                    for (int c = 0; c < NCOMP; ++c) O[c][b] = MFMA32(pf[c], vf, O[c][b]);
                }
                asm volatile("" ::: "memory");
                if (DH == 128 && s == 1) { if (more) tile_store_k<DH, NCOMP>(kreg, kbuf, tid); }
            }
            if (DH != 128) { if (more) tile_store_k<DH, NCOMP>(kreg, kbuf, tid); }
            if constexpr (BGI) { bg_store(*bg, bgv, bgg, lane); bg->h += bg->step; bg_load(*bg, bgv, bgg, lane); }
            __syncthreads();
        };
        int t = 0;
        if constexpr (BG) {
            int n = 0; if (bg->h < BG_NH) { n = (BG_NH - 1 - bg->h) / bg->step + 1; const int fit = (ntiles - 1) / 2; n = (n < fit) ? n : fit; }
            if (n > 0) { bg_load(*bg, bgv, bgg, lane);
#pragma unroll 1
                for (int g = 0; g < n; ++g, t += 2) { body(t, BoolT<true>{}, BoolT<false>{}); body(t + 1, BoolT<true>{}, BoolT<true>{}); } } }
        for (; t < ntiles - 1; ++t) body(t, BoolT<true>{}, BoolT<false>{});
        body(ntiles - 1, BoolT<false>{}, BoolT<false>{});
        lsum += __shfl_xor(lsum, 32);
        if (h == 0) lbuf[((compA * NRB + rbA) * 2 + kh) * 32 + r] = lsum;
        __syncthreads();
    }
};

template <bool BG = false>
__device__ __forceinline__ void diff_unit(Frame& F, int bh, int c, BgConv* bg = nullptr) {
    typedef AttnUnit<128, 2, 2> AU;
    const int b = bh >> 2, hd = bh & 3;
    const bf16* Z = WSP(bf16, WS_Z); const float* sc = WSP(float, WS_SC);
    AU u; u.Q = Z + (size_t)(b * SEQ + 64 * c) * NZ + ZQ_DIFF + hd * 256; u.ldq = NZ; u.K = Z + (size_t)(b * SEQ) * NZ + ZK_DIFF + hd * 256; u.ldk = NZ;
    u.V = Z + (size_t)(b * SEQ) * NZ + ZV_DIFF + hd * 256; u.ldv = NZ; u.ntiles = c + 1; u.qg = F.in[8]; u.m2 = sc[1];
    f32x16 O[2][2];
    u.template run<BG>(F.lds, O, bg);
    int tid = F.tid; asm volatile("" : "+v"(tid));
    const int lane = tid & 63, wid = F.wave, r = lane & 31, h = lane >> 5, dvp = wid & 3, rbB = wid >> 2;
    LAS unsigned char* lds = F.lds;
    const LAS float* lbuf = (const LAS float*)(lds + AT_L);
    const float lam = sc[0];
    if (tid < 256) ((LAS float*)(lds + AT_G + 1024))[tid] = F.in[14][tid] * (1.0f - LAM_INIT);
#pragma unroll
    for (int i = 0; i < 16; ++i) { const int q = crow(i, h);
        const float l1 = lbuf[((0 * 2 + rbB) * 2 + 0) * 32 + q] + lbuf[((0 * 2 + rbB) * 2 + 1) * 32 + q];
        const float l2 = lbuf[((1 * 2 + rbB) * 2 + 0) * 32 + q] + lbuf[((1 * 2 + rbB) * 2 + 1) * 32 + q];
        const float i1 = frcp(l1), i2 = lam * frcp(l2);
        LAS unsigned char* orow = lds + (32 * rbB + q) * 1024; const int sw = (q & 1) << 4;
        *(LAS float*)(orow + (((64 * dvp + r) * 4) ^ sw)) = O[0][0][i] * i1 - O[1][0][i] * i2;
        *(LAS float*)(orow + (((64 * dvp + 32 + r) * 4) ^ sw)) = O[0][1][i] * i1 - O[1][1][i] * i2; }
    __syncthreads();
    { const int l = tid >> 3, sw = (l & 1) << 4;
      const LAS unsigned char* orow = lds + l * 1024;
      const LAS f32x4* gnt = (const LAS f32x4*)(lds + AT_G + 1024);
      f32x4 o[4][2]; float ss = 0.f;
#pragma unroll
      for (int i = 0; i < 4; ++i) { const int ch = (tid & 7) + 8 * i;
          o[i][0] = *(const LAS f32x4*)(orow + ((ch * 32) ^ sw)); o[i][1] = *(const LAS f32x4*)(orow + ((ch * 32 + 16) ^ sw));
#pragma unroll
          for (int e = 0; e < 4; ++e) ss += o[i][0][e] * o[i][0][e] + o[i][1][e] * o[i][1][e]; }
      ss += __shfl_xor(ss, 1); ss += __shfl_xor(ss, 2); ss += __shfl_xor(ss, 4);
      const float rn = frsq(ss * (1.0f / 256.0f) + NORM_EPS);
      bf16* Y = (bf16*)F.out + (size_t)TOK * 1024 + (size_t)(b * SEQ + 64 * c + l) * 1024 + hd * 256 + (tid & 7) * 8;
#pragma unroll
      for (int i = 0; i < 4; ++i) { const int ch = (tid & 7) + 8 * i;
          const f32x4 g0 = gnt[2 * ch], g1 = gnt[2 * ch + 1];
          u32x4 w;
          w.x = pk2(o[i][0][0] * rn * g0[0], o[i][0][1] * rn * g0[1]); w.y = pk2(o[i][0][2] * rn * g0[2], o[i][0][3] * rn * g0[3]);
          w.z = pk2(o[i][1][0] * rn * g1[0], o[i][1][1] * rn * g1[1]); w.w = pk2(o[i][1][2] * rn * g1[2], o[i][1][3] * rn * g1[3]);
          *(u32x4*)(Y + 64 * i) = w; } }
    __syncthreads();
}
__device__ __forceinline__ void mem_unit(Frame& F, int b, int hd, int qb) {
    typedef AttnUnit<256, 1, 4> AU;
    const bf16* Z = WSP(bf16, WS_Z); const bf16* KVM = WSP(bf16, WS_KVM); const float* sc = WSP(float, WS_SC);
    AU u; u.Q = Z + (size_t)(b * SEQ + 128 * qb) * NZ + ZQ_MEM + hd * 256; u.ldq = NZ; u.K = KVM + (size_t)(b * NMEM) * 2048 + hd * 256; u.ldk = 2048;
    u.V = KVM + (size_t)(b * NMEM) * 2048 + 1024 + hd * 256; u.ldv = 2048; u.ntiles = 4; u.qg = F.in[15]; u.m2 = sc[2];
    f32x16 O[1][4];
    u.run(F.lds, O);
    const int lane = F.lane, wid = F.wave, r = lane & 31, h = lane >> 5, dvp = wid & 1, rbB = wid >> 1;
    const LAS float* lbuf = (const LAS float*)(F.lds + AT_L);
    bf16* Y = WSP(bf16, WS_YMEM);
#pragma unroll
    for (int i = 0; i < 16; ++i) { const int q = crow(i, h);
        const float il = frcp(lbuf[(rbB * 2 + 0) * 32 + q] + lbuf[(rbB * 2 + 1) * 32 + q]);
        bf16* yp = Y + (size_t)(b * SEQ + 128 * qb + 32 * rbB + q) * 1024 + hd * 256 + 128 * dvp + r;
#pragma unroll
        for (int blk = 0; blk < 4; ++blk) yp[32 * blk] = (bf16)(pk2(O[0][blk][i] * il, 0.f) & 0xffffu); }
    __syncthreads();
}

constexpr int GL_LA = 0;
constexpr int GL_VT = 32768;
constexpr int GL_KT = GL_VT + 36864;
constexpr int GL_KD = GL_KT + 20480;
constexpr int GL_ATT = GL_KD + 17408;
constexpr int GL_RED = GL_ATT + 9216;
constexpr int GL_SEG = GL_RED + 2048;
constexpr int GL_GY = GL_SEG + 2048;
static_assert(GL_GY + 32768 <= LDSCTL_OFF, "GLA LDS");
__device__ __forceinline__ void gla_load_la(LAS unsigned char* lds, const bf16* src, int tid) {
    const bf16* p = src + (size_t)(tid >> 3) * NZ + (tid & 7) * 8;
#pragma unroll
    for (int i = 0; i < 2; ++i) { const u32x4 v = *(const u32x4*)(p + 64 * i); LAS float* d = (LAS float*)(lds + GL_LA) + (tid >> 3) * 128 + ((tid & 7) + 8 * i) * 8;
        *(LAS f32x4*)d = (f32x4){bflo(v.x), bfhi(v.x), bflo(v.y), bfhi(v.y)}; *(LAS f32x4*)(d + 4) = (f32x4){bflo(v.z), bfhi(v.z), bflo(v.w), bfhi(v.w)}; }
}
__device__ __forceinline__ void gla_cumsum(LAS unsigned char* lds, int tid) {
    LAS float* la = (LAS float*)(lds + GL_LA) + (tid >> 7) * 16 * 128 + (tid & 127); LAS float* seg = (LAS float*)(lds + GL_SEG);
    float v[16];
#pragma unroll
    for (int i = 0; i < 16; ++i) v[i] = la[i * 128];
#pragma unroll
    for (int i = 1; i < 16; ++i) v[i] += v[i - 1];
    seg[tid] = v[15];
    __syncthreads();
    float off = 0.f;
#pragma unroll
    for (int sgi = 0; sgi < 3; ++sgi) off += (sgi < (tid >> 7)) ? seg[sgi * 128 + (tid & 127)] : 0.f;
#pragma unroll
    for (int i = 0; i < 16; ++i) la[i * 128] = v[i] + off;
}
__device__ __forceinline__ void gla_inc_unit(Frame& F, int bh, int n) {
    int tid = F.tid; asm volatile("" : "+v"(tid));
    const int lane = tid & 63, wid = F.wave, h = lane >> 5, b16 = (lane >> 4) & 1, q4 = (lane & 15) >> 2, p4 = lane & 3;
    const int b = bh >> 2, hd = bh & 3;
    const bf16* zrow = WSP(bf16, WS_Z) + (size_t)(b * SEQ + 64 * n) * NZ;
    LAS unsigned char* lds = F.lds;
    gla_load_la(lds, zrow + ZA_GLA + hd * 128, tid);
    u32x4 kr[2]; { const bf16* p = zrow + ZK_GLA + hd * 128 + (size_t)(tid >> 3) * NZ + (tid & 7) * 8; kr[0] = *(const u32x4*)p; kr[1] = *(const u32x4*)(p + 64); }
    { u32x4 vr[4]; tile_load(vr, zrow + ZV_GLA + hd * 256, NZ, tid); tile_store_raw(vr, lds + GL_VT, tid); }
    __syncthreads();
    gla_cumsum(lds, tid);
    __syncthreads();
    const LAS float* la = (const LAS float*)(lds + GL_LA);
#pragma unroll
    for (int i = 0; i < 2; ++i) { const int l = tid >> 3, d0 = ((tid & 7) + 8 * i) * 8;
        const f32x4 e0 = *(const LAS f32x4*)(la + 63 * 128 + d0), e1 = *(const LAS f32x4*)(la + 63 * 128 + d0 + 4), c0 = *(const LAS f32x4*)(la + l * 128 + d0), c1 = *(const LAS f32x4*)(la + l * 128 + d0 + 4);
        u32x4 w;
        w.x = pk2(bflo(kr[i].x) * fexp(e0[0] - c0[0]), bfhi(kr[i].x) * fexp(e0[1] - c0[1])); w.y = pk2(bflo(kr[i].y) * fexp(e0[2] - c0[2]), bfhi(kr[i].y) * fexp(e0[3] - c0[3]));
        w.z = pk2(bflo(kr[i].z) * fexp(e1[0] - c1[0]), bfhi(kr[i].z) * fexp(e1[1] - c1[1])); w.w = pk2(bflo(kr[i].w) * fexp(e1[2] - c1[2]), bfhi(kr[i].w) * fexp(e1[3] - c1[3]));
        *(LAS u32x4*)(lds + GL_KT + l * 320 + d0 * 2) = w; }
    if (tid < 128) WSP(float, WS_DEC)[(size_t)(bh * 64 + n) * 128 + tid] = fexp(la[63 * 128 + tid]);
    __syncthreads();
    f32x16 acc[4];
#pragma unroll
    for (int c = 0; c < 4; ++c)
#pragma unroll
        for (int i = 0; i < 16; ++i) acc[c][i] = 0.f;
#pragma unroll
    for (int s = 0; s < 4; ++s) {
        const bf16x8 af = trfrag(lds + GL_VT + (16 * s + 8 * h + q4) * VST + (32 * wid + 16 * b16 + 4 * p4) * 2, 4 * VST);
#pragma unroll
        for (int c = 0; c < 4; ++c) { const bf16x8 bf = trfrag(lds + GL_KT + (16 * s + 8 * h + q4) * 320 + (32 * c + 16 * b16 + 4 * p4) * 2, 4 * 320); acc[c] = MFMA32(af, bf, acc[c]); }
    }
    bf16* sb = WSP(bf16, WS_SB) + (size_t)(bh * 64 + n) * 256 * 128;
#pragma unroll
    for (int c = 0; c < 4; ++c)
#pragma unroll
        for (int i = 0; i < 16; ++i) sb[(size_t)(32 * wid + crow(i, h)) * 128 + 32 * c + (lane & 31)] = (bf16)(pk2(acc[c][i], 0.f) & 0xffffu);
    __syncthreads();
}
__device__ __forceinline__ void gla_scan(Frame& F) {
    const int NT = F.G * 512;
    for (int e = F.vcu * 512 + F.tid; e < 8 * 256 * 64; e += NT) {
        const int bh = e >> 14, rem = e & 16383, dv = rem >> 6, dk = (rem & 63) * 2;
        unsigned* sb = (unsigned*)(WSP(bf16, WS_SB) + (size_t)bh * 64 * 256 * 128 + (size_t)dv * 128 + dk);
        const float* dec = WSP(float, WS_DEC) + (size_t)bh * 64 * 128 + dk;
        float s0 = 0.f, s1 = 0.f;
#pragma unroll 8
        for (int n = 0; n < 64; ++n) { const unsigned inc = sb[(size_t)n * 256 * 64]; const f32x2 d = *(const f32x2*)(dec + n * 128);
            sb[(size_t)n * 256 * 64] = pk2(s0, s1); s0 = d.x * s0 + bflo(inc); s1 = d.y * s1 + bfhi(inc); }
    }
}
__device__ __forceinline__ void gla_out_unit(Frame& F, int bh, int n) {
    int tid = F.tid; asm volatile("" : "+v"(tid));
    const int lane = tid & 63, wid = F.wave, r = lane & 31, h = lane >> 5, b16 = (lane >> 4) & 1, q4 = (lane & 15) >> 2, p4 = lane & 3;
    const int b = bh >> 2, hd = bh & 3;
    const bf16* zrow = WSP(bf16, WS_Z) + (size_t)(b * SEQ + 64 * n) * NZ;
    LAS unsigned char* lds = F.lds;
    const bf16* sb = WSP(bf16, WS_SB) + (size_t)(bh * 64 + n) * 256 * 128 + (size_t)(32 * wid + r) * 128 + 8 * h;
    bf16x8 sf[8];
#pragma unroll
    for (int s = 0; s < 8; ++s) sf[s] = *(const bf16x8*)(sb + 16 * s);
    gla_load_la(lds, zrow + ZA_GLA + hd * 128, tid);
    u32x4 qr[2], kr[2];
    { const bf16* p = zrow + ZQ_GLA + hd * 128 + (size_t)(tid >> 3) * NZ + (tid & 7) * 8; qr[0] = *(const u32x4*)p; qr[1] = *(const u32x4*)(p + 64); }
    { const bf16* p = zrow + ZK_GLA + hd * 128 + (size_t)(tid >> 3) * NZ + (tid & 7) * 8; kr[0] = *(const u32x4*)p; kr[1] = *(const u32x4*)(p + 64); }
    { u32x4 vr[4]; tile_load(vr, zrow + ZV_GLA + hd * 256, NZ, tid); tile_store_raw(vr, lds + GL_VT, tid); }
    u32x4 gr[4]; tile_load(gr, zrow + ZG_GLA + hd * 256, NZ, tid);
    if (tid < 256) ((LAS float*)(lds + GL_RED))[tid] = F.in[7][tid];
    __syncthreads();
    gla_cumsum(lds, tid);
    __syncthreads();
    const LAS float* la = (const LAS float*)(lds + GL_LA);
    const float qs = 0.08838834764831845f;
#pragma unroll
    for (int i = 0; i < 2; ++i) { const int l = tid >> 3, d0 = ((tid & 7) + 8 * i) * 8;
        const f32x4 c0 = *(const LAS f32x4*)(la + l * 128 + d0), c1 = *(const LAS f32x4*)(la + l * 128 + d0 + 4);
        float ep[8], en[8];
#pragma unroll
        for (int e = 0; e < 4; ++e) { ep[e] = fexp(c0[e]); en[e] = fexp(-c0[e]); ep[4 + e] = fexp(c1[e]); en[4 + e] = fexp(-c1[e]); }
        u32x4 wq, wk;
        wq.x = pk2(bflo(qr[i].x) * qs * ep[0], bfhi(qr[i].x) * qs * ep[1]); wq.y = pk2(bflo(qr[i].y) * qs * ep[2], bfhi(qr[i].y) * qs * ep[3]);
        wq.z = pk2(bflo(qr[i].z) * qs * ep[4], bfhi(qr[i].z) * qs * ep[5]); wq.w = pk2(bflo(qr[i].w) * qs * ep[6], bfhi(qr[i].w) * qs * ep[7]);
        wk.x = pk2(bflo(kr[i].x) * en[0], bfhi(kr[i].x) * en[1]); wk.y = pk2(bflo(kr[i].y) * en[2], bfhi(kr[i].y) * en[3]);
        wk.z = pk2(bflo(kr[i].z) * en[4], bfhi(kr[i].z) * en[5]); wk.w = pk2(bflo(kr[i].w) * en[6], bfhi(kr[i].w) * en[7]);
        *(LAS u32x4*)(lds + GL_KT + l * 272 + d0 * 2) = wq; *(LAS u32x4*)(lds + GL_KD + l * 272 + d0 * 2) = wk; }
    __syncthreads();
    if (wid < 4) { const int mb = wid >> 1, lb = wid & 1; f32x16 st;
#pragma unroll
        for (int i = 0; i < 16; ++i) st[i] = 0.f;
#pragma unroll
        for (int s = 0; s < 8; ++s) { const bf16x8 kf = *(const LAS bf16x8*)(lds + GL_KD + (32 * mb + r) * 272 + (16 * s + 8 * h) * 2), qf = *(const LAS bf16x8*)(lds + GL_KT + (32 * lb + r) * 272 + (16 * s + 8 * h) * 2);
            st = MFMA32(kf, qf, st); }
        const int lrow = 32 * lb + r;
#pragma unroll
        for (int g = 0; g < 4; ++g) { float v[4];
#pragma unroll
            for (int e = 0; e < 4; ++e) { const int m = 32 * mb + 8 * g + 4 * h + e; v[e] = (m <= lrow) ? st[4 * g + e] : 0.f; }
            u32x2 w; w.x = pk2(v[0], v[1]); w.y = pk2(v[2], v[3]);
            *(LAS u32x2*)(lds + GL_ATT + lrow * PST + (32 * mb + 8 * g + 4 * h) * 2) = w; } }
    f32x16 acc[2];
#pragma unroll
    for (int lb = 0; lb < 2; ++lb)
#pragma unroll
        for (int i = 0; i < 16; ++i) acc[lb][i] = 0.f;
#pragma unroll
    for (int s = 0; s < 8; ++s)
#pragma unroll
        for (int lb = 0; lb < 2; ++lb) { const bf16x8 qf = *(const LAS bf16x8*)(lds + GL_KT + (32 * lb + r) * 272 + (16 * s + 8 * h) * 2); acc[lb] = MFMA32(qf, sf[s], acc[lb]); }
    __syncthreads();
#pragma unroll
    for (int s = 0; s < 4; ++s) { const bf16x8 vf = trfrag(lds + GL_VT + (16 * s + 8 * h + q4) * VST + (32 * wid + 16 * b16 + 4 * p4) * 2, 4 * VST);
#pragma unroll
        for (int lb = 0; lb < 2; ++lb) { const bf16x8 af = *(const LAS bf16x8*)(lds + GL_ATT + (32 * lb + r) * PST + (16 * s + 8 * h) * 2); acc[lb] = MFMA32(af, vf, acc[lb]); } }
#pragma unroll
    for (int lb = 0; lb < 2; ++lb)
#pragma unroll
        for (int i = 0; i < 16; ++i) { const int lr = crow(i, h);
            *(LAS float*)(lds + (lb ? GL_GY : GL_LA) + lr * 1024 + (((32 * wid + r) * 4) ^ ((lr & 1) << 4))) = acc[lb][i]; }
    __syncthreads();
    { const int l = tid >> 3, sw = (l & 1) << 4;
      const LAS unsigned char* orow = lds + ((l & 32) ? GL_GY : GL_LA) + (l & 31) * 1024;
      const LAS f32x4* gnt = (const LAS f32x4*)(lds + GL_RED);
      f32x4 o[4][2]; float ss = 0.f;
#pragma unroll
      for (int i = 0; i < 4; ++i) { const int c = (tid & 7) + 8 * i;
          o[i][0] = *(const LAS f32x4*)(orow + ((c * 32) ^ sw)); o[i][1] = *(const LAS f32x4*)(orow + ((c * 32 + 16) ^ sw));
#pragma unroll
          for (int e = 0; e < 4; ++e) ss += o[i][0][e] * o[i][0][e] + o[i][1][e] * o[i][1][e]; }
      ss += __shfl_xor(ss, 1); ss += __shfl_xor(ss, 2); ss += __shfl_xor(ss, 4);
      const float rn = frsq(ss * (1.0f / 256.0f) + NORM_EPS);
      bf16* Y = (bf16*)F.out + (size_t)(b * SEQ + 64 * n + l) * 1024 + hd * 256 + (tid & 7) * 8;
#pragma unroll
      for (int i = 0; i < 4; ++i) { const int c = (tid & 7) + 8 * i;
          const f32x4 g0 = gnt[2 * c], g1 = gnt[2 * c + 1];
          const unsigned gw[4] = {gr[i].x, gr[i].y, gr[i].z, gr[i].w};
          float y[8];
#pragma unroll
          for (int e = 0; e < 4; ++e) { const float ga = bflo(gw[e]), gb = bfhi(gw[e]);
              const float oa = (e < 2) ? o[i][0][2 * e] : o[i][1][2 * e - 4], ob = (e < 2) ? o[i][0][2 * e + 1] : o[i][1][2 * e - 3];
              const float na = (e < 2) ? g0[2 * e] : g1[2 * e - 4], nb = (e < 2) ? g0[2 * e + 1] : g1[2 * e - 3];
              y[2 * e] = oa * rn * na * (ga * sigmoidf_(ga)); y[2 * e + 1] = ob * rn * nb * (gb * sigmoidf_(gb)); }
          u32x4 w; w.x = pk2(y[0], y[1]); w.y = pk2(y[2], y[3]); w.z = pk2(y[4], y[5]); w.w = pk2(y[6], y[7]);
          *(u32x4*)(Y + 64 * i) = w; } }
    __syncthreads();
}

constexpr int N_PHASES = 9;
struct Args { const float* in[25]; float* out; unsigned char* ws; int ph_lo, ph_hi, li, pad; };
__global__ void __launch_bounds__(NWAVES * 64, 2) mk_fwd(Args args) {
    extern __shared__ __attribute__((aligned(16))) unsigned char lds_raw[];
    Frame F;
    F.lds = (LAS unsigned char*)lds_raw;
    F.tid = threadIdx.x; F.lane = F.tid & 63; F.wave = __builtin_amdgcn_readfirstlane(F.tid >> 6);
    F.G = gridDim.x; { const int bx = blockIdx.x; F.vcu = (F.G % 8 == 0) ? (bx % 8) * (F.G / 8) + bx / 8 : bx; }
#pragma unroll
    for (int i = 0; i < 25; ++i) F.in[i] = args.in[i];
    F.out = args.out; F.ws = args.ws;
    volatile LAS unsigned* MISC = (volatile LAS unsigned*)(F.lds + MISC_OFF);
    for (int u = F.tid; u < (LDS_BYTES - LDSCTL_OFF) / 4; u += NWAVES * 64) ((LAS unsigned*)(F.lds + LDSCTL_OFF))[u] = 0u;
    __syncthreads();
    gu32* ctl = (gu32*)(F.ws + WS_CTL);
    XcdBarrier bar; bar.bar = (unsigned*)(ctl + CW_BAR); bar.x = 0; bar.st = nullptr;
    if (MK_N_LAUNCHES == 1) bar = xcd_barrier_post((unsigned*)(ctl + CW_BAR), MISC + 8);
#define GRID_BAR() do { if (MK_N_LAUNCHES == 1) xcd_barrier(bar); } while (0)
    const int lo = args.ph_lo, hi = args.ph_hi;
#ifndef PHMASK
#define PHMASK 0x1ff
#endif
#define IN(k) (((PHMASK >> (k)) & 1) && lo <= (k) && (k) < hi)
#define BOTH(k) (IN(k) && IN((k) + 1))
#ifndef REPMASK
#define REPMASK 0
#endif
#define NREP(k) ((((REPMASK) >> (k)) & 1) ? rt2 : 1)
    const int G = F.G; const int rt2 = 1 + (args.ph_hi > 0);

    if (IN(0)) { for (int rep = 0; rep < NREP(0); ++rep) { p0_prologue(F); __syncthreads(); } if (BOTH(0)) GRID_BAR(); }
    if (IN(1)) {
        pg8::SchedP1 S; S.tm.init(TOK, NZ, WGM_P1); S.G = G; S.c = (int)blockIdx.x; S.A = (const char*)XBP; S.B = (const char*)WSP(bf16, WS_W1T);
        S.A2 = (const char*)WSP(bf16, WS_MEMB); S.B2 = (const char*)WSP(bf16, WS_WKVT); S.tstep = (size_t)256 * DM * 2;
        pg8::Epi1 E{WSP(bf16, WS_Z), WSP(bf16, WS_GATES), WSP(bf16, WS_KVM), WSP(float, WS_RINVX), WSP(float, WS_RINVM), F.in[6], F.in[20]};
#ifndef ONLY8
        for (int rep = 0; rep < NREP(1); ++rep) pg8::gemm_phase<pg8::Epi1, pg8::SchedP1, true, true>(F.lds, DM, S, E);
#endif
        { const int nfull = (S.tm.nwg + 16) % G;
          if (nfull > 0 && (int)blockIdx.x >= nfull) p1_tail_convert(F, nfull, G - nfull); else if (nfull == 0) p1_tail_convert(F, 0, G); }
        { pg8::SchedPlain S8; S8.tm.init(TOK, NGT, WGM_P1); S8.G = G; S8.c = (int)blockIdx.x; S8.A = (const char*)(F.ws + WS_XQ); S8.B = (const char*)(F.ws + WS_WG8); S8.tstep = (size_t)256 * DM;
          pg8::EpiG EG{WSP(unsigned char, WS_GATES), WSP(float, WS_RINVX), F.in[20]};
#ifndef NO8
          pg8::gemm_phase8<pg8::EpiG, pg8::SchedPlain, true, true>(F.lds, DM / 2, S8, EG);
#endif
        }
        if (BOTH(1)) GRID_BAR();
    }
    if (IN(2)) {
        { const int gw = F.vcu * NWAVES + F.wave, NGW = G * NWAVES;
            for (int it = gw; it < (MEMROWS / 8) * 4; it += NGW) knorm8<256>(WSP(bf16, WS_KVM) + (size_t)((it >> 2) * 8) * 2048 + (it & 3) * 256, 2048, F.in[16], F.lane);
            for (int it = gw; it < (TOK / 8) * 8; it += NGW) knorm8<128>(WSP(bf16, WS_Z) + (size_t)((it >> 3) * 8) * NZ + ZK_DIFF + (it & 7) * 128, NZ, F.in[9], F.lane); }
        for (int rep = 0; rep < NREP(2); ++rep) for (int u = F.vcu; u < 512; u += G) gla_inc_unit(F, u >> 6, u & 63);
        if (BOTH(2)) GRID_BAR();
    }
    if (IN(3)) { gla_scan(F); for (int rep = 0; rep < NREP(4); ++rep) for (int u = F.vcu; u < 256; u += G) mem_unit(F, u >> 7, (u >> 5) & 3, u & 31); if (BOTH(3)) GRID_BAR(); }
    if (IN(4)) {
#ifndef NO_GLAOUT
        for (int rep = 0; rep < NREP(6); ++rep) for (int u = F.vcu; u < 512; u += G) gla_out_unit(F, u >> 6, u & 63);
#endif
#ifndef NO_DIFF
        { BgConv bg; bg.src = F.in[23]; bg.gain = F.in[22]; bg.dst = WSP(bf16, WS_WFIT); bg.h = F.vcu * NWAVES + F.wave; bg.step = G * NWAVES;
          for (int rep = 0; rep < NREP(5); ++rep) for (int u = F.vcu; u < 256; u += G) { const int bh = u >> 5, c = u & 31; diff_unit<true>(F, bh, 63 - c, &bg); diff_unit<true>(F, bh, c, &bg); }
          for (; bg.h < BG_NH; bg.h += bg.step) { f32x4 v[4], gv; bg_load(bg, v, gv, F.lane); bg_store(bg, v, gv, F.lane); } }
#endif
        if (BOTH(4)) GRID_BAR();
    }
    if (IN(5)) {
        pg8::SchedP3 S; S.tm.init(TOK, DM, WGM_P3); S.G = G; S.c = (int)blockIdx.x; S.A = (const char*)F.out; S.A2 = (const char*)WSP(bf16, WS_YMEM); S.B = (const char*)WSP(bf16, WS_WBT);
        S.tstep = (size_t)256 * 1024 * 2; S.astride = (size_t)TOK * 1024 * 2; S.bstride = (size_t)DM * 1024 * 2;
        pg8::Epi3 E{WSP(unsigned char, WS_GATES), WSP(bf16, WS_MERGED)};
        for (int rep = 0; rep < NREP(7); ++rep) pg8::gemm_phase<pg8::Epi3, pg8::SchedP3, true, true>(F.lds, 1024, S, E);
        if (BOTH(5)) GRID_BAR();
    }
    if (IN(6)) {
        pg8::SchedPlain S; S.tm.init(TOK, DM, WGM_P4); S.G = G; S.c = (int)blockIdx.x; S.A = (const char*)WSP(bf16, WS_MERGED); S.B = (const char*)WSP(bf16, WS_WOT); S.tstep = (size_t)256 * DM * 2;
        pg8::Epi4 E{XBP, WSP(bf16, WS_X1B), WSP(float, WS_SS8)};
        for (int rep = 0; rep < NREP(8); ++rep) pg8::gemm_phase<pg8::Epi4, pg8::SchedPlain, false, true>(F.lds, DM, S, E);
        if (BOTH(6)) GRID_BAR();
    }
    if (IN(7)) {
        pg8::SchedPlain S; S.tm.init(TOK, 2 * DFF, WGM_P5); S.G = G; S.c = (int)blockIdx.x; S.A = (const char*)WSP(bf16, WS_X1B); S.B = (const char*)WSP(bf16, WS_WFIT); S.tstep = (size_t)256 * DM * 2;
        pg8::Epi5 E{WSP(float, WS_SS8), WSP(bf16, WS_ACT)};
        for (int rep = 0; rep < NREP(9); ++rep) pg8::gemm_phase<pg8::Epi5, pg8::SchedPlain, true, true>(F.lds, DM, S, E);
        { const int nfull = S.tm.nwg % G;
          if (nfull > 0 && (int)blockIdx.x >= nfull) p5_tail_convert(F, nfull, G - nfull); else if (nfull == 0) p5_tail_convert(F, 0, G); }
        if (BOTH(7)) GRID_BAR();
    }
    if (IN(8)) {
        pg8::SchedPlain S; S.tm.init(TOK, DM, WGM_P6); S.G = G; S.c = (int)blockIdx.x; S.A = (const char*)WSP(bf16, WS_ACT); S.B = (const char*)WSP(bf16, WS_WFDT); S.tstep = (size_t)256 * DFF * 2;
        pg8::Epi6 E{WSP(bf16, WS_X1B), F.out};
        pg8::gemm_phase<pg8::Epi6, pg8::SchedPlain, true, true>(F.lds, DFF, S, E);
    }
#undef IN
#undef BOTH
}

extern "C" void kernel_launch(void* const* d_in, const int* in_sizes, int n_in, void* d_out, int out_size, void* d_ws, size_t ws_size, hipStream_t stream) {
    static int grid = 0;
    if (grid == 0) {
        if (n_in != 25 || in_sizes[0] != TOK * DM || out_size != TOK * DM || ws_size < WS_END) {
            fprintf(stderr, "kernel_launch: unexpected problem: n_in %d in0 %d out %d ws %zu (need %zu)\n", n_in, n_in > 0 ? in_sizes[0] : -1, out_size, ws_size, (size_t)WS_END); grid = -1; return; }
        int dev = 0, cus = 0, per_cu = 0;
        if (hipGetDevice(&dev) != hipSuccess || hipDeviceGetAttribute(&cus, hipDeviceAttributeMultiprocessorCount, dev) != hipSuccess) { grid = -1; return; }
        if (hipFuncSetAttribute((const void*)mk_fwd, hipFuncAttributeMaxDynamicSharedMemorySize, LDS_BYTES) != hipSuccess) { fprintf(stderr, "kernel_launch: hipFuncSetAttribute failed\n"); grid = -1; return; }
        if (hipOccupancyMaxActiveBlocksPerMultiprocessor(&per_cu, (const void*)mk_fwd, NWAVES * 64, LDS_BYTES) != hipSuccess || per_cu < 1) { fprintf(stderr, "kernel_launch: occupancy query says %d\n", per_cu); per_cu = 1; }
        (void)hipGetLastError();
        grid = cus;
        if (grid != 256) fprintf(stderr, "kernel_launch: note: %d CUs (P4's epilogue expects 256 workgroups)\n", grid);
    }
    if (grid < 0) return;
    (void)hipMemsetAsync((char*)d_ws + WS_CTL, 0, CTL_ZERO_BYTES, stream);
    Args a{};
    for (int i = 0; i < 25; ++i) a.in[i] = (const float*)d_in[i];
    a.out = (float*)d_out; a.ws = (unsigned char*)d_ws;
    if (MK_N_LAUNCHES == 1) {
        a.ph_lo = 0; a.ph_hi = N_PHASES; a.li = 0;
        hipLaunchKernelGGL(mk_fwd, dim3(grid), dim3(NWAVES * 64), LDS_BYTES, stream, a);
    } else {
        for (int li = 0; li < N_PHASES; ++li) { a.ph_lo = li; a.ph_hi = li + 1; a.li = li; hipLaunchKernelGGL(mk_fwd, dim3(grid), dim3(NWAVES * 64), LDS_BYTES, stream, a); }
    }
}
```

Measured before the change: 1.184 ms.

## Split grid barriers into arrive/wait, fuse K-norms into GEMM epilogue, chain branch merge

Splits the XCD grid barrier into separate arrive and wait halves so independent work (gate GEMM, GLA increments, memory attention, scan, diff attention) can run between them instead of behind full barriers. The diff and memory key RMS-norms move into the projection GEMM epilogue through an LDS cross-wave reduction, and the separate knorm pass is dropped. The branch-merge GEMM now chains its accumulators across the three branches, rescaling by gate ratios instead of reloading and re-adding partial results. Some Z columns move into the 8-bit gate GEMM, and the SwiGLU 1/rms values are precomputed into an LDS table. These changes add reordering and numerical risk: gates are clamped to at least 1 so the ratio never divides by zero, and the quantized gate ratios lose precision.

```diff
diff --git a/kernel.hip b/kernel.hip
--- a/kernel.hip
+++ b/kernel.hip
@@ -29,6 +29,7 @@
 constexpr int DFF = 5632;
 constexpr int NZ = 7680;
 constexpr int NGT = 6144;
+constexpr int NG8 = 8192;
 constexpr int N1 = NZ + NGT;
 constexpr int ZQ_GLA = 0, ZK_GLA = 512, ZV_GLA = 1024, ZG_GLA = 2048, ZQ_DIFF = 3072, ZK_DIFF = 4096, ZV_DIFF = 5120, ZQ_MEM = 6144, ZA_GLA = 7168;
 constexpr int WIN_LD = 7184;
@@ -50,8 +51,7 @@
 constexpr size_t WS_RA = 24 * MiB;
 constexpr size_t WS_W1T = WS_RA;
 constexpr size_t WS_WG8 = WS_RA + 30 * MiB;
-constexpr size_t WS_XQ = WS_RA + 42 * MiB;
-constexpr size_t WS_YMEM = WS_RA + 44 * MiB;
+constexpr size_t WS_XQ = WS_RA + 46 * MiB;
 constexpr size_t OUT_XB = 32 * MiB;
 constexpr size_t WS_WKVT = WS_RA + 90 * MiB;
 constexpr size_t WS_MEMB = WS_RA + 98 * MiB;
@@ -65,6 +65,7 @@
 constexpr size_t WS_ACT = WS_RZ;
 constexpr size_t WS_RG = 248 * MiB;
 constexpr size_t WS_GATES = WS_RG;
+constexpr size_t WS_YMEM = WS_RG + 48 * MiB;
 constexpr size_t WS_X1B = WS_RG;
 constexpr size_t WS_END = 344 * MiB;
 constexpr int CW_TMO = 0, CW_BAR = 4096;
@@ -124,15 +125,15 @@
     }
 };
 struct SchedPlain {
-    TileMap tm; int G, c; const char* A; const char* B; size_t tstep;
-    __device__ __forceinline__ bool next(int i, Unit& u) const { const long L = (long)i * G + c; if (L >= tm.nwg) return false; tm.map((int)L, u.pm, u.pn); u.sub = 0; return true; }
+    TileMap tm; int G, c; const char* A; const char* B; size_t tstep; int pn0 = 0;
+    __device__ __forceinline__ bool next(int i, Unit& u) const { const long L = (long)i * G + c; if (L >= tm.nwg) return false; tm.map((int)L, u.pm, u.pn); u.pn += pn0; u.sub = i; return true; }
     __device__ __forceinline__ const char* aptr(const Unit& u) const { return A + (size_t)u.pm * tstep; }
     __device__ __forceinline__ const char* bptr(const Unit& u) const { return B + (size_t)u.pn * tstep; }
 };
 struct SchedP1 {
     TileMap tm; int G, c; const char* A; const char* B; const char* A2; const char* B2; size_t tstep;
     __device__ __forceinline__ bool next(int i, Unit& u) const {
-        long L = (long)i * G + c; if (L < tm.nwg) { tm.map((int)L, u.pm, u.pn); u.sub = 0; return true; }
+        long L = (long)i * G + c; if (L < tm.nwg) { tm.map((int)L, u.pm, u.pn); if (u.pn >= 10) u.pn += 2; u.sub = 0; return true; }
         L -= tm.nwg; if (L < 16) { u.pm = (int)(L & 1); u.pn = (int)(L >> 1); u.sub = 1; return true; } return false; }
     __device__ __forceinline__ const char* aptr(const Unit& u) const { return (u.sub ? A2 : A) + (size_t)u.pm * tstep; }
     __device__ __forceinline__ const char* bptr(const Unit& u) const { return (u.sub ? B2 : B) + (size_t)u.pn * tstep; }
@@ -147,8 +148,8 @@
 typedef f32x4 Acc[2][2][4][2];
 
 struct Epi1 {
-    static constexpr bool PERM = true, AFTER_DRAIN = false;
-    bf16* Z; bf16* GT; bf16* KVM; const float* rinvx; const float* rinvm; const float* b_alpha; const float* b_gate;
+    static constexpr bool PERM = true, AFTER_DRAIN = false; static constexpr bool CHAIN = false;
+    bf16* Z; bf16* GT; bf16* KVM; const float* rinvx; const float* rinvm; const float* b_alpha; const float* b_gate; const float* gk; const float* gkm; LAS unsigned char* lds;
     __device__ __forceinline__ void operator()(const Acc& acc, const Unit& u, int wr, int wc, int fr, int fq) const {
         const int row0 = u.pm * BM + wr * 64 + fr; const int colt = u.pn * BM + wc * 32 + 8 * fq;
         int kind; bf16* base; int ld; const float* bias = nullptr; const float* rv = rinvx;
@@ -166,6 +167,38 @@
         for (int ai = 0; ai < 2; ++ai)
 #pragma unroll
             for (int m = 0; m < 4; ++m) rsv[ai][m] = rv[row0 + ai * HALF + m * 16];
+        const bool kn_mem = u.sub && u.pn < 4;
+        if (kn_mem || (!u.sub && u.pn >= ZK_DIFF / BM && u.pn < ZV_DIFF / BM)) {
+            LAS float* P = (LAS float*)(lds + RING_BYTES);
+#pragma unroll
+            for (int ai = 0; ai < 2; ++ai)
+#pragma unroll
+                for (int m = 0; m < 4; ++m) { const float rs = rsv[ai][m];
+#pragma unroll
+                    for (int bj = 0; bj < 2; ++bj) { const f32x4 v0 = acc[ai][bj][m][0] * rs, v1 = acc[ai][bj][m][1] * rs;
+                        float sq = (v0[0] * v0[0] + v0[1] * v0[1]) + (v0[2] * v0[2] + v0[3] * v0[3]) + (v1[0] * v1[0] + v1[1] * v1[1]) + (v1[2] * v1[2] + v1[3] * v1[3]);
+                        sq += __shfl_xor(sq, 16); sq += __shfl_xor(sq, 32);
+                        if (fq == 0) P[((ai * HALF + wr * 64 + m * 16 + fr) * 2 + bj) * 4 + wc] = sq; } }
+            LDS_WAIT(); __builtin_amdgcn_s_barrier(); asm volatile("" ::: "memory");
+            const float* gb = (kn_mem ? gkm : gk) + wc * 32 + 8 * fq; const int gstep = kn_mem ? HALF : 0;
+            f32x4 gg[2][2];
+#pragma unroll
+            for (int bj = 0; bj < 2; ++bj) { gg[bj][0] = *(const f32x4*)(gb + bj * gstep); gg[bj][1] = *(const f32x4*)(gb + bj * gstep + 4); }
+#pragma unroll
+            for (int ai = 0; ai < 2; ++ai)
+#pragma unroll
+                for (int m = 0; m < 4; ++m) { const int row = row0 + ai * HALF + m * 16; const float rs = rsv[ai][m]; bf16* rowp = base + (size_t)row * ld;
+                    const LAS f32x4* pp = (const LAS f32x4*)(P + (ai * HALF + wr * 64 + m * 16 + fr) * 8); const f32x4 pa = pp[0], pb = pp[1];
+                    const float ta = (pa[0] + pa[1]) + (pa[2] + pa[3]), tb = (pb[0] + pb[1]) + (pb[2] + pb[3]);
+#pragma unroll
+                    for (int bj = 0; bj < 2; ++bj) {
+                        const float rn = frsq(kn_mem ? (ta + tb) * (1.0f / 256.0f) + NORM_EPS : (bj ? tb : ta) * (1.0f / 128.0f) + NORM_EPS) * rs;
+                        const f32x4 v0 = acc[ai][bj][m][0] * rn * gg[bj][0], v1 = acc[ai][bj][m][1] * rn * gg[bj][1];
+                        u32x4 w; w.x = pk2(v0[0], v0[1]); w.y = pk2(v0[2], v0[3]); w.z = pk2(v1[0], v1[1]); w.w = pk2(v1[2], v1[3]);
+                        *(u32x4*)(rowp + bj * HALF) = w; } }
+            LDS_WAIT(); __builtin_amdgcn_s_barrier(); asm volatile("" ::: "memory");
+            return;
+        }
 #pragma unroll
         for (int ai = 0; ai < 2; ++ai)
 #pragma unroll
@@ -183,10 +216,36 @@
     }
 };
 struct EpiG {
-    static constexpr bool PERM = true, AFTER_DRAIN = false;
-    unsigned char* GT; const float* rinvx; const float* b_gate;
+    static constexpr bool PERM = true, AFTER_DRAIN = false; static constexpr bool CHAIN = false;
+    unsigned char* GT; const float* rinvx; const float* b_gate; bf16* Z; const float* b_alpha;
     __device__ __forceinline__ void operator()(const Acc& acc, const Unit& u, int wr, int wc, int fr, int fq) const {
         const int row0 = u.pm * BM + wr * 64 + fr; const int colt = u.pn * BM + wc * 32 + 8 * fq;
+        if (u.pn >= 24) {
+            const int zc = ((u.pn < 28) ? 6144 + (u.pn - 24) * BM : (u.pn < 30) ? 7168 + (u.pn - 28) * BM : 2560 + (u.pn - 30) * BM) + wc * 32 + 8 * fq;
+            const bool isa = (u.pn >= 28 && u.pn < 30);
+            f32x4 bb[2][2];
+#pragma unroll
+            for (int bj = 0; bj < 2; ++bj)
+#pragma unroll
+                for (int n = 0; n < 2; ++n) bb[bj][n] = isa ? *(const f32x4*)(b_alpha + (zc - 7168) + bj * HALF + 4 * n) : (f32x4){0.f, 0.f, 0.f, 0.f};
+            float rz[2][4];
+#pragma unroll
+            for (int ai = 0; ai < 2; ++ai)
+#pragma unroll
+                for (int m = 0; m < 4; ++m) rz[ai][m] = rinvx[row0 + ai * HALF + m * 16] * (1.0f / 512.0f);
+#pragma unroll
+            for (int ai = 0; ai < 2; ++ai)
+#pragma unroll
+                for (int m = 0; m < 4; ++m) { const int row = row0 + ai * HALF + m * 16; const float rs = rz[ai][m]; bf16* rowp = Z + (size_t)row * NZ + zc;
+#pragma unroll
+                    for (int bj = 0; bj < 2; ++bj) { f32x4 v0 = acc[ai][bj][m][0] * rs + bb[bj][0], v1 = acc[ai][bj][m][1] * rs + bb[bj][1];
+                        if (isa) {
+#pragma unroll
+                            for (int e = 0; e < 4; ++e) { v0[e] = logsigmoidf_(v0[e]) * 0.0625f; v1[e] = logsigmoidf_(v1[e]) * 0.0625f; } }
+                        u32x4 w; w.x = pk2(v0[0], v0[1]); w.y = pk2(v0[2], v0[3]); w.z = pk2(v1[0], v1[1]); w.w = pk2(v1[2], v1[3]);
+                        *(u32x4*)(rowp + bj * HALF) = w; } }
+            return;
+        }
         f32x4 bv[2][2];
 #pragma unroll
         for (int bj = 0; bj < 2; ++bj)
@@ -205,40 +264,49 @@
                 for (int bj = 0; bj < 2; ++bj) { f32x4 v0 = acc[ai][bj][m][0] * rs + bv[bj][0], v1 = acc[ai][bj][m][1] * rs + bv[bj][1];
                     unsigned q0[4], q1[4];
 #pragma unroll
-                    for (int e = 0; e < 4; ++e) { q0[e] = (unsigned)(sigmoidf_(v0[e]) * 255.0f + 0.5f); q1[e] = (unsigned)(sigmoidf_(v1[e]) * 255.0f + 0.5f); }
+                    for (int e = 0; e < 4; ++e) { q0[e] = (unsigned)fmaxf(sigmoidf_(v0[e]) * 255.0f + 0.5f, 1.0f); q1[e] = (unsigned)fmaxf(sigmoidf_(v1[e]) * 255.0f + 0.5f, 1.0f); }
                     u32x2 w; w.x = q0[0] | (q0[1] << 8) | (q0[2] << 16) | (q0[3] << 24); w.y = q1[0] | (q1[1] << 8) | (q1[2] << 16) | (q1[3] << 24);
                     *(u32x2*)(rowp + bj * HALF) = w; } }
     }
 };
 struct Epi3 {
-    static constexpr bool PERM = true, AFTER_DRAIN = false;
+    static constexpr bool PERM = true, AFTER_DRAIN = false, CHAIN = true;
     const unsigned char* GT; bf16* MERGED;
-    __device__ __forceinline__ void operator()(const Acc& acc, const Unit& u, int wr, int wc, int fr, int fq) const {
+    static __device__ __forceinline__ float ub(unsigned w, int i) { return (float)((w >> (8 * i)) & 0xffu); }
+    __device__ __forceinline__ void chain(Acc& acc, const Unit& u, int wr, int wc, int fr, int fq) const {
         const int row0 = u.pm * BM + wr * 64 + fr; const int col0 = u.pn * BM + wc * 32 + 8 * fq;
+        const int sub = u.sub, subn = (u.sub < 2) ? u.sub + 1 : 2;
 #pragma unroll
         for (int ai = 0; ai < 2; ++ai) {
-            u32x2 g[4][2]; u32x4 p[4][2];
+            u32x2 g[4][2], h[4][2];
 #pragma unroll
             for (int m = 0; m < 4; ++m)
 #pragma unroll
-                for (int bj = 0; bj < 2; ++bj) { const int row = row0 + ai * HALF + m * 16, col = col0 + bj * HALF;
-                    g[m][bj] = *(const u32x2*)(GT + (size_t)row * NGT + u.sub * DM + col);
-                    if (u.sub > 0) p[m][bj] = *(const u32x4*)(MERGED + (size_t)row * DM + col); else p[m][bj] = (u32x4){0u, 0u, 0u, 0u}; }
+                for (int bj = 0; bj < 2; ++bj) { const unsigned char* p = GT + (size_t)(row0 + ai * HALF + m * 16) * NGT + col0 + bj * HALF;
+                    g[m][bj] = *(const u32x2*)(p + sub * DM); h[m][bj] = *(const u32x2*)(p + subn * DM); }
 #pragma unroll
             for (int m = 0; m < 4; ++m)
 #pragma unroll
-                for (int bj = 0; bj < 2; ++bj) { const int row = row0 + ai * HALF + m * 16, col = col0 + bj * HALF; const u32x2 gg = g[m][bj]; const u32x4 pp = p[m][bj];
-                    const f32x4 a0 = acc[ai][bj][m][0] * (1.0f / 255.0f), a1 = acc[ai][bj][m][1] * (1.0f / 255.0f);
-                    u32x4 w;
-                    w.x = pk2(a0[0] * (float)(gg.x & 0xffu) + bflo(pp.x), a0[1] * (float)((gg.x >> 8) & 0xffu) + bfhi(pp.x)); w.y = pk2(a0[2] * (float)((gg.x >> 16) & 0xffu) + bflo(pp.y), a0[3] * (float)(gg.x >> 24) + bfhi(pp.y));
-                    w.z = pk2(a1[0] * (float)(gg.y & 0xffu) + bflo(pp.z), a1[1] * (float)((gg.y >> 8) & 0xffu) + bfhi(pp.z)); w.w = pk2(a1[2] * (float)((gg.y >> 16) & 0xffu) + bflo(pp.w), a1[3] * (float)(gg.y >> 24) + bfhi(pp.w));
-                    *(u32x4*)(MERGED + (size_t)row * DM + col) = w; }
+                for (int bj = 0; bj < 2; ++bj) { const u32x2 gg = g[m][bj], hh = h[m][bj];
+                    float sc[8];
+                    if (sub < 2) {
+#pragma unroll
+                        for (int e = 0; e < 8; ++e) sc[e] = ub(e < 4 ? gg.x : gg.y, e & 3) * frcp(ub(e < 4 ? hh.x : hh.y, e & 3));
+                    } else {
+#pragma unroll
+                        for (int e = 0; e < 8; ++e) sc[e] = ub(e < 4 ? gg.x : gg.y, e & 3) * (1.0f / 255.0f);
+                    }
+                    f32x4 a0 = acc[ai][bj][m][0], a1 = acc[ai][bj][m][1];
+                    a0 *= (f32x4){sc[0], sc[1], sc[2], sc[3]}; a1 *= (f32x4){sc[4], sc[5], sc[6], sc[7]};
+                    if (sub < 2) { acc[ai][bj][m][0] = a0; acc[ai][bj][m][1] = a1; }
+                    else { u32x4 w; w.x = pk2(a0[0], a0[1]); w.y = pk2(a0[2], a0[3]); w.z = pk2(a1[0], a1[1]); w.w = pk2(a1[2], a1[3]);
+                        *(u32x4*)(MERGED + (size_t)(row0 + ai * HALF + m * 16) * DM + col0 + bj * HALF) = w; } }
             asm volatile("" ::: "memory");
         }
     }
 };
 struct Epi4 {
-    static constexpr bool PERM = true, AFTER_DRAIN = true;
+    static constexpr bool PERM = true, AFTER_DRAIN = true; static constexpr bool CHAIN = false;
     const bf16* X; bf16* X1B; float* SS8;
     __device__ __forceinline__ void fused(Acc& acc, const Unit& u, int wr, int wc, int fr, int fq, LAS unsigned char* lds, int wid, int lane) const {
         LAS float* P = (LAS float*)lds;
@@ -270,18 +338,15 @@
     }
 };
 struct Epi5 {
-    static constexpr bool PERM = true, AFTER_DRAIN = false;
-    const float* SS8; bf16* ACT;
+    static constexpr bool PERM = true, AFTER_DRAIN = false; static constexpr bool CHAIN = false;
+    const LAS float* RTAB; bf16* ACT;
     __device__ __forceinline__ void operator()(const Acc& acc, const Unit& u, int wr, int wc, int fr, int fq) const {
         const int row0 = u.pm * BM + wr * 64 + fr; const int col0 = u.pn * HALF + wc * 32 + 8 * fq;
         float rsv[2][4];
 #pragma unroll
         for (int ai = 0; ai < 2; ++ai)
 #pragma unroll
-            for (int m = 0; m < 4; ++m) { const int row = row0 + ai * HALF + m * 16;
-                const f32x4 s0 = *(const f32x4*)(SS8 + (size_t)row * 8), s1 = *(const f32x4*)(SS8 + (size_t)row * 8 + 4);
-                const float ss = ((s0[0] + s0[1]) + (s0[2] + s0[3])) + ((s1[0] + s1[1]) + (s1[2] + s1[3]));
-                rsv[ai][m] = frsq(ss * (1.0f / DM) + NORM_EPS); }
+            for (int m = 0; m < 4; ++m) rsv[ai][m] = RTAB[u.sub * BM + ai * HALF + wr * 64 + m * 16 + fr];
 #pragma unroll
         for (int ai = 0; ai < 2; ++ai)
 #pragma unroll
@@ -296,7 +361,7 @@
     }
 };
 struct Epi6 {
-    static constexpr bool PERM = true, AFTER_DRAIN = false;
+    static constexpr bool PERM = true, AFTER_DRAIN = false; static constexpr bool CHAIN = false;
     const bf16* X1B; float* OUT;
     __device__ __forceinline__ void operator()(const Acc& acc, const Unit& u, int wr, int wc, int fr, int fq) const {
         const int row0 = u.pm * BM + wr * 64 + fr; const int col0 = u.pn * BM + wc * 32 + 8 * fq;
@@ -404,8 +469,9 @@
             }
         }
         if constexpr (ALIGN_EPI) { if (wr == 0) PG8_BAR; }
-        if constexpr (!Epi::AFTER_DRAIN) { E(acc, cur, wr, wc, fr, fq); }
+        if constexpr (!Epi::AFTER_DRAIN) { if constexpr (Epi::CHAIN) E.chain(acc, cur, wr, wc, fr, fq); else E(acc, cur, wr, wc, fr, fq); }
         if (!has_next) break;
+        if (!(Epi::CHAIN && nxt.sub != 0))
 #pragma unroll
         for (int a = 0; a < 2; ++a)
 #pragma unroll
@@ -586,34 +652,35 @@
     }
     nloc = mine > 0u ? mine : 1u; nx = cnt > 0u ? cnt : 1u;
 }
-__device__ __forceinline__ void xcd_barrier(const XcdBarrier& b) {
+__device__ __forceinline__ void xcd_arrive(const XcdBarrier& b) {
     asm volatile("s_waitcnt vmcnt(0)" ::: "memory");
     __syncthreads();
     if (threadIdx.x == 0) {
         unsigned* bar = b.bar;
         __builtin_amdgcn_s_waitcnt(0);
-        unsigned nloc = b.st[0], nx = b.st[1];
+        unsigned nloc = b.st[0], nx = b.st[1]; const unsigned n = b.st[2];
         if (nloc == 0u) { xcd_barrier_complete(bar, b.x, nloc, nx); b.st[0] = nloc; b.st[1] = nx; }
         const unsigned old = xb_add(&bar[XB_XSUB(b.x)], 1u);
-        const unsigned gen = old / nloc;
-        if (old + 1u == (gen + 1u) * nloc) {
+        if (old + 1u == (n + 1u) * nloc) {
             __builtin_amdgcn_fence(__ATOMIC_RELEASE, "agent");
             asm volatile("s_waitcnt vmcnt(0)" ::: "memory");
-            const unsigned og = xb_add(&bar[XB_TOP], 1u);
-            const unsigned tg = og / nx;
-            if (og + 1u == (tg + 1u) * nx) xb_add(&bar[XB_TOPGEN], 1u);
-            else XB_SPIN(xb_ld(&bar[XB_TOPGEN]) == tg, bar);
-            __builtin_amdgcn_fence(__ATOMIC_ACQUIRE, "agent");
-            xb_add(&bar[XB_XGEN(b.x)], 1u);
-            asm volatile("s_waitcnt vmcnt(0)" ::: "memory");
-        } else {
-            XB_SPIN(xb_ld(&bar[XB_XGEN(b.x)]) == gen, bar);
-            __builtin_amdgcn_fence(__ATOMIC_ACQUIRE, "agent");
-            asm volatile("s_waitcnt vmcnt(0)" ::: "memory");
+            (void)xb_add(&bar[XB_TOP], 1u);
         }
     }
-    __syncthreads();
-}
+}
+__device__ __forceinline__ void xcd_wait(const XcdBarrier& b) {
+    if (threadIdx.x == 0) {
+        unsigned* bar = b.bar;
+        const unsigned nx = b.st[1], n = b.st[2];
+        { const unsigned target = (n + 1u) * nx; unsigned _sp = 0; while (xb_ld(&bar[XB_TOP]) < target) { __builtin_amdgcn_s_sleep(2);
+              if ((++_sp & 255u) == 0u) { if (xb_ld(&bar[XB_TMO])) break; if (_sp > XB_SPIN_CAP) { atomicAdd(&bar[XB_TMO], 1u); break; } } } }
+        __builtin_amdgcn_fence(__ATOMIC_ACQUIRE, "agent");
+        asm volatile("s_waitcnt vmcnt(0)" ::: "memory");
+        b.st[2] = n + 1u;
+    }
+    __syncthreads();
+}
+__device__ __forceinline__ void xcd_barrier(const XcdBarrier& b) { xcd_arrive(b); xcd_wait(b); }
 
 struct Frame {
     LAS unsigned char* lds;
@@ -649,18 +716,24 @@
     for (int i = 0; i < 4; ++i) { u32x4 o; o.x = pk2(v[0][i] * g[0], v[1][i] * g[1]); o.y = pk2(v[2][i] * g[2], v[3][i] * g[3]); o.z = pk2(v[4][i] * g[4], v[5][i] * g[5]); o.w = pk2(v[6][i] * g[6], v[7][i] * g[7]);
         *(GAS u32x4*)(d + (size_t)i * t.K) = o; }
 }
-__device__ __forceinline__ void tr_alpha(const float* win, const float* wup, const float* gain, bf16* dst, int k0, int n0, int lane) {
+__device__ __forceinline__ void tr_alpha(const float* win, const float* wup, const float* gain, unsigned char* dst8, int k0, int n0, int lane) {
     const int lk = lane & 7, ln = lane >> 3;
     f32x4 wu[16];
 #pragma unroll
     for (int r = 0; r < 16; ++r) wu[r] = *(const f32x4*)(wup + r * 512 + n0 + 4 * ln);
+    f32x4 av[8][4];
+#pragma unroll
+    for (int j = 0; j < 8; ++j) { const float* a = win + (size_t)(k0 + 8 * lk + j) * WIN_LD + 3072;
+#pragma unroll
+        for (int r4 = 0; r4 < 4; ++r4) av[j][r4] = *(const f32x4*)(a + 4 * r4); }
+    asm volatile("" ::: "memory");
     f32x4 v[8];
 #pragma unroll
-    for (int j = 0; j < 8; ++j) { const float* a = win + (size_t)(k0 + 8 * lk + j) * WIN_LD + 3072; f32x4 acc = {0.f, 0.f, 0.f, 0.f};
-#pragma unroll
-        for (int r4 = 0; r4 < 4; ++r4) { const f32x4 av = *(const f32x4*)(a + 4 * r4); acc += wu[4 * r4] * av[0] + wu[4 * r4 + 1] * av[1] + wu[4 * r4 + 2] * av[2] + wu[4 * r4 + 3] * av[3]; }
+    for (int j = 0; j < 8; ++j) { f32x4 acc = {0.f, 0.f, 0.f, 0.f};
+#pragma unroll
+        for (int r4 = 0; r4 < 4; ++r4) acc += wu[4 * r4] * av[j][r4][0] + wu[4 * r4 + 1] * av[j][r4][1] + wu[4 * r4 + 2] * av[j][r4][2] + wu[4 * r4 + 3] * av[j][r4][3];
         v[j] = acc; }
-    TrItem t; t.f8 = 0; t.src = nullptr; t.gain = gain + k0; t.dst = dst + (size_t)n0 * DM + k0; t.ldw = 0; t.K = DM;
+    TrItem t; t.f8 = 1; t.src = nullptr; t.gain = gain + k0; t.dst = (bf16*)(dst8 + (size_t)n0 * DM + k0); t.ldw = 0; t.K = DM;
     tr_store(v, t, lane);
 }
 __device__ __forceinline__ void row_to_bf16(const float* xrow, bf16* orow, float* rinv, int lane, unsigned* qrow = nullptr) {
@@ -679,13 +752,20 @@
 }
 
 __device__ __forceinline__ TrItem p0_item(Frame& F, int r) {
-    constexpr int I_A = 32 * 96, I_B = 32 * 128, I_G = 32 * 192;
+    constexpr int I_A = 32 * 80, I_B = 32 * 96;
     const float* w_in = F.in[4]; const float* g_mix = F.in[2]; bf16* W1T = WSP(bf16, WS_W1T);
     TrItem t; t.f8 = 0;
-    if (r < I_A) { const int kb = r / 96, nb = r % 96; t.src = w_in + (size_t)(64 * kb) * WIN_LD + 32 * nb; t.ldw = WIN_LD; t.gain = g_mix + 64 * kb; t.dst = W1T + (size_t)(32 * nb) * DM + 64 * kb; t.K = DM; return t; } r -= I_A;
-    if (r < I_B) { const int kb = r / 128, nb = r % 128; t.src = w_in + (size_t)(64 * kb) * WIN_LD + 3088 + 32 * nb; t.ldw = WIN_LD; t.gain = g_mix + 64 * kb; t.dst = W1T + (size_t)(3072 + 32 * nb) * DM + 64 * kb; t.K = DM; return t; } r -= I_B;
-    if (r < I_G) { const int kb = r / 192, nb = r % 192; t.src = F.in[19] + (size_t)(64 * kb) * NGT + 32 * nb; t.ldw = NGT; t.gain = g_mix + 64 * kb; t.dst = (bf16*)(F.ws + WS_WG8 + (size_t)(32 * nb) * DM + 64 * kb); t.K = DM; t.f8 = 1; return t; } r -= I_G;
+    if (r < I_A) { const int kb = r / 80, nb = r % 80; t.src = w_in + (size_t)(64 * kb) * WIN_LD + 32 * nb; t.ldw = WIN_LD; t.gain = g_mix + 64 * kb; t.dst = W1T + (size_t)(32 * nb) * DM + 64 * kb; t.K = DM; return t; } r -= I_A;
+    if (r < I_B) { const int kb = r / 96, nb = r % 96; t.src = w_in + (size_t)(64 * kb) * WIN_LD + 3088 + 32 * nb; t.ldw = WIN_LD; t.gain = g_mix + 64 * kb; t.dst = W1T + (size_t)(3072 + 32 * nb) * DM + 64 * kb; t.K = DM; return t; } r -= I_B;
     { const int kb = r / 64, nb = r % 64; t.src = F.in[17] + (size_t)(64 * kb) * 2048 + 32 * nb; t.ldw = 2048; t.gain = F.in[3] + 64 * kb; t.dst = WSP(bf16, WS_WKVT) + (size_t)(32 * nb) * DM + 64 * kb; t.K = DM; return t; }
+}
+__device__ __forceinline__ TrItem p0g_item(Frame& F, int r) {
+    TrItem t; t.f8 = 1;
+    if (r < 32 * 192) { const int kb = r / 192, nb = r % 192; t.src = F.in[19] + (size_t)(64 * kb) * NGT + 32 * nb; t.ldw = NGT; t.gain = F.in[2] + 64 * kb; t.dst = (bf16*)(F.ws + WS_WG8 + (size_t)(32 * nb) * DM + 64 * kb); t.K = DM; return t; } r -= 32 * 192;
+    if (r < 32 * 32) { const int kb = r / 32, nb = r % 32;
+        t.src = F.in[4] + (size_t)(64 * kb) * WIN_LD + 6160 + 32 * nb; t.ldw = WIN_LD; t.gain = F.in[2] + 64 * kb; t.dst = (bf16*)(F.ws + WS_WG8 + (size_t)(6144 + 32 * nb) * DM + 64 * kb); t.K = DM; return t; } r -= 32 * 32;
+    { const int kb = r / 16, nb = r % 16;
+        t.src = F.in[4] + (size_t)(64 * kb) * WIN_LD + 2560 + 32 * nb; t.ldw = WIN_LD; t.gain = F.in[2] + 64 * kb; t.dst = (bf16*)(F.ws + WS_WG8 + (size_t)(7680 + 32 * nb) * DM + 64 * kb); t.K = DM; return t; }
 }
 __device__ __forceinline__ TrItem p1t_item(Frame& F, int r) {
     constexpr int I_BR = 3 * 16 * 64;
@@ -711,9 +791,9 @@
 
 __device__ __forceinline__ void p0_prologue(Frame& F) {
     const int gw = F.vcu * NWAVES + F.wave, NGW = F.G * NWAVES;
-    constexpr int NITEMS = 32 * 96 + 32 * 128 + 32 * 192 + 32 * 64;
+    constexpr int NITEMS = 32 * 80 + 32 * 96 + 32 * 64;
+    for (int it = NGW - 1 - gw; it < 32 * 16; it += NGW) { const int kb = it / 16, nb = it % 16; tr_alpha(F.in[4], F.in[5], F.in[2], F.ws + WS_WG8 + (size_t)7168 * DM, 64 * kb, 32 * nb, F.lane); }
     TR_RUN(p0_item, NITEMS);
-    for (int it = gw; it < 32 * 16; it += NGW) { const int kb = it / 16, nb = it % 16; tr_alpha(F.in[4], F.in[5], F.in[2], WSP(bf16, WS_W1T) + (size_t)ZA_GLA * DM, 64 * kb, 32 * nb, F.lane); }
     for (int m = gw; m < TOK; m += NGW) row_to_bf16(F.in[0] + (size_t)m * DM, XBP + (size_t)m * DM, WSP(float, WS_RINVX) + m, F.lane, (unsigned*)(F.ws + WS_XQ + (size_t)m * DM));
     for (int m = gw; m < MEMROWS; m += NGW) row_to_bf16(F.in[1] + (size_t)m * DM, WSP(bf16, WS_MEMB) + (size_t)m * DM, WSP(float, WS_RINVM) + m, F.lane);
     if (gw == 0) {
@@ -727,6 +807,10 @@
         if (l == 0) { float* sc = WSP(float, WS_SC); sc[0] = expf(d1) - expf(d2) + LAM_INIT; sc[1] = 11.313708499f * gq * gk * LOG2E; sc[2] = 16.0f * mq * mk * LOG2E; }
     }
 }
+__device__ __forceinline__ void p0_gates(Frame& F) {
+    const int gw = F.vcu * NWAVES + F.wave, NGW = F.G * NWAVES;
+    TR_RUN(p0g_item, 32 * 192 + 32 * 32 + 32 * 16);
+}
 __device__ __forceinline__ void p2_convert(Frame& F) {
     const int gw = F.vcu * NWAVES + F.wave, NGW = F.G * NWAVES;
     TR_RUN(p2_item, 32 * 352);
@@ -780,6 +864,7 @@
 
 constexpr int AT_K = 0, AT_V = 34816, AT_P = AT_V + 36864, AT_G = AT_P + 18432, AT_L = AT_G + 2048, AT_R = AT_L + 1024, AT_END = AT_R + 1024;
 static_assert(AT_END <= RING_BYTES, "attention LDS");
+static_assert(RING_BYTES + 256 * 2 * 4 * 4 <= LDSCTL_OFF, "Epi1 K-norm scratch");
 constexpr int VST = 576, PST = 144;
 
 __device__ __forceinline__ void tile_load(u32x4 (&r)[4], const bf16* base, int ld, int tid) {
@@ -1159,6 +1244,8 @@
 }
 
 constexpr int N_PHASES = 9;
+constexpr int BM_ROWS = 256;
+static_assert(RING_BYTES + 8 * 256 * 4 <= LDSCTL_OFF, "P5 1/rms table");
 struct Args { const float* in[25]; float* out; unsigned char* ws; int ph_lo, ph_hi, li, pad; };
 __global__ void __launch_bounds__(NWAVES * 64, 2) mk_fwd(Args args) {
     extern __shared__ __attribute__((aligned(16))) unsigned char lds_raw[];
@@ -1188,43 +1275,70 @@
 #define NREP(k) ((((REPMASK) >> (k)) & 1) ? rt2 : 1)
     const int G = F.G; const int rt2 = 1 + (args.ph_hi > 0);
 
-    if (IN(0)) { for (int rep = 0; rep < NREP(0); ++rep) { p0_prologue(F); __syncthreads(); } if (BOTH(0)) GRID_BAR(); }
+#if MK_N_LAUNCHES == 1
+    { p0_prologue(F); xcd_arrive(bar); p0_gates(F); xcd_wait(bar); xcd_arrive(bar); }
+#else
+    if (IN(0)) { for (int rep = 0; rep < NREP(0); ++rep) { p0_prologue(F); p0_gates(F); __syncthreads(); } if (BOTH(0)) GRID_BAR(); }
+#endif
     if (IN(1)) {
-        pg8::SchedP1 S; S.tm.init(TOK, NZ, WGM_P1); S.G = G; S.c = (int)blockIdx.x; S.A = (const char*)XBP; S.B = (const char*)WSP(bf16, WS_W1T);
+        pg8::SchedP1 S; S.tm.init(TOK, 22 * 256, WGM_P1); S.G = G; S.c = (int)blockIdx.x; S.A = (const char*)XBP; S.B = (const char*)WSP(bf16, WS_W1T);
         S.A2 = (const char*)WSP(bf16, WS_MEMB); S.B2 = (const char*)WSP(bf16, WS_WKVT); S.tstep = (size_t)256 * DM * 2;
-        pg8::Epi1 E{WSP(bf16, WS_Z), WSP(bf16, WS_GATES), WSP(bf16, WS_KVM), WSP(float, WS_RINVX), WSP(float, WS_RINVM), F.in[6], F.in[20]};
+        pg8::Epi1 E{WSP(bf16, WS_Z), WSP(bf16, WS_GATES), WSP(bf16, WS_KVM), WSP(float, WS_RINVX), WSP(float, WS_RINVM), F.in[6], F.in[20], F.in[9], F.in[16], F.lds};
 #ifndef ONLY8
         for (int rep = 0; rep < NREP(1); ++rep) pg8::gemm_phase<pg8::Epi1, pg8::SchedP1, true, true>(F.lds, DM, S, E);
 #endif
         { const int nfull = (S.tm.nwg + 16) % G;
           if (nfull > 0 && (int)blockIdx.x >= nfull) p1_tail_convert(F, nfull, G - nfull); else if (nfull == 0) p1_tail_convert(F, 0, G); }
+#if MK_N_LAUNCHES == 1
+        xcd_wait(bar);
+#endif
+        { pg8::SchedPlain S8; S8.tm.init(TOK, 8 * 256, WGM_P1); S8.pn0 = 24; S8.G = G; S8.c = (int)blockIdx.x; S8.A = (const char*)(F.ws + WS_XQ); S8.B = (const char*)(F.ws + WS_WG8); S8.tstep = (size_t)256 * DM;
+          pg8::EpiG EG{WSP(unsigned char, WS_GATES), WSP(float, WS_RINVX), F.in[20], WSP(bf16, WS_Z), F.in[6]};
+          pg8::gemm_phase8<pg8::EpiG, pg8::SchedPlain, true, true>(F.lds, DM / 2, S8, EG); }
+#if MK_N_LAUNCHES == 1
+        xcd_arrive(bar);
+#endif
         { pg8::SchedPlain S8; S8.tm.init(TOK, NGT, WGM_P1); S8.G = G; S8.c = (int)blockIdx.x; S8.A = (const char*)(F.ws + WS_XQ); S8.B = (const char*)(F.ws + WS_WG8); S8.tstep = (size_t)256 * DM;
-          pg8::EpiG EG{WSP(unsigned char, WS_GATES), WSP(float, WS_RINVX), F.in[20]};
+          pg8::EpiG EG{WSP(unsigned char, WS_GATES), WSP(float, WS_RINVX), F.in[20], WSP(bf16, WS_Z), F.in[6]};
 #ifndef NO8
           pg8::gemm_phase8<pg8::EpiG, pg8::SchedPlain, true, true>(F.lds, DM / 2, S8, EG);
 #endif
         }
+#if MK_N_LAUNCHES == 1
+        xcd_wait(bar);
+#else
         if (BOTH(1)) GRID_BAR();
-    }
+#endif
+    }
+#if MK_N_LAUNCHES == 1
+    {
+        BgConv bg; bg.src = F.in[23]; bg.gain = F.in[22]; bg.dst = WSP(bf16, WS_WFIT); bg.h = F.vcu * NWAVES + F.wave; bg.step = G * NWAVES;
+        for (int u = F.vcu; u < 512; u += G) gla_inc_unit(F, u >> 6, u & 63);
+        xcd_arrive(bar);
+        for (int u = F.vcu; u < 256; u += G) mem_unit(F, u >> 7, (u >> 5) & 3, u & 31);
+        xcd_wait(bar);
+        gla_scan(F);
+        xcd_arrive(bar);
+        for (int u = F.vcu; u < 256; u += G) { const int bh = u >> 5, c = u & 31; diff_unit<true>(F, bh, 63 - c, &bg); diff_unit<true>(F, bh, c, &bg); }
+        xcd_wait(bar);
+        for (int u = F.vcu; u < 512; u += G) gla_out_unit(F, u >> 6, u & 63);
+        for (; bg.h < BG_NH; bg.h += bg.step) { f32x4 v[4], gv; bg_load(bg, v, gv, F.lane); bg_store(bg, v, gv, F.lane); }
+        GRID_BAR();
+    }
+#else
     if (IN(2)) {
-        { const int gw = F.vcu * NWAVES + F.wave, NGW = G * NWAVES;
-            for (int it = gw; it < (MEMROWS / 8) * 4; it += NGW) knorm8<256>(WSP(bf16, WS_KVM) + (size_t)((it >> 2) * 8) * 2048 + (it & 3) * 256, 2048, F.in[16], F.lane);
-            for (int it = gw; it < (TOK / 8) * 8; it += NGW) knorm8<128>(WSP(bf16, WS_Z) + (size_t)((it >> 3) * 8) * NZ + ZK_DIFF + (it & 7) * 128, NZ, F.in[9], F.lane); }
         for (int rep = 0; rep < NREP(2); ++rep) for (int u = F.vcu; u < 512; u += G) gla_inc_unit(F, u >> 6, u & 63);
         if (BOTH(2)) GRID_BAR();
     }
     if (IN(3)) { gla_scan(F); for (int rep = 0; rep < NREP(4); ++rep) for (int u = F.vcu; u < 256; u += G) mem_unit(F, u >> 7, (u >> 5) & 3, u & 31); if (BOTH(3)) GRID_BAR(); }
     if (IN(4)) {
-#ifndef NO_GLAOUT
         for (int rep = 0; rep < NREP(6); ++rep) for (int u = F.vcu; u < 512; u += G) gla_out_unit(F, u >> 6, u & 63);
-#endif
-#ifndef NO_DIFF
         { BgConv bg; bg.src = F.in[23]; bg.gain = F.in[22]; bg.dst = WSP(bf16, WS_WFIT); bg.h = F.vcu * NWAVES + F.wave; bg.step = G * NWAVES;
           for (int rep = 0; rep < NREP(5); ++rep) for (int u = F.vcu; u < 256; u += G) { const int bh = u >> 5, c = u & 31; diff_unit<true>(F, bh, 63 - c, &bg); diff_unit<true>(F, bh, c, &bg); }
           for (; bg.h < BG_NH; bg.h += bg.step) { f32x4 v[4], gv; bg_load(bg, v, gv, F.lane); bg_store(bg, v, gv, F.lane); } }
+        if (BOTH(4)) GRID_BAR();
+    }
 #endif
-        if (BOTH(4)) GRID_BAR();
-    }
     if (IN(5)) {
         pg8::SchedP3 S; S.tm.init(TOK, DM, WGM_P3); S.G = G; S.c = (int)blockIdx.x; S.A = (const char*)F.out; S.A2 = (const char*)WSP(bf16, WS_YMEM); S.B = (const char*)WSP(bf16, WS_WBT);
         S.tstep = (size_t)256 * 1024 * 2; S.astride = (size_t)TOK * 1024 * 2; S.bstride = (size_t)DM * 1024 * 2;
@@ -1240,8 +1354,13 @@
     }
     if (IN(7)) {
         pg8::SchedPlain S; S.tm.init(TOK, 2 * DFF, WGM_P5); S.G = G; S.c = (int)blockIdx.x; S.A = (const char*)WSP(bf16, WS_X1B); S.B = (const char*)WSP(bf16, WS_WFIT); S.tstep = (size_t)256 * DM * 2;
-        pg8::Epi5 E{WSP(float, WS_SS8), WSP(bf16, WS_ACT)};
-        for (int rep = 0; rep < NREP(9); ++rep) pg8::gemm_phase<pg8::Epi5, pg8::SchedPlain, true, true>(F.lds, DM, S, E);
+        { LAS float* rt = (LAS float*)(F.lds + RING_BYTES); const float* ss8 = WSP(float, WS_SS8);
+          for (int e = F.tid; e < 8 * BM_ROWS; e += NWAVES * 64) { const int ord = e >> 8, row = e & 255; pg8::Unit uu;
+              if (S.next(ord, uu)) { const float* p = ss8 + (size_t)(uu.pm * BM_ROWS + row) * 8; const f32x4 s0 = *(const f32x4*)p, s1 = *(const f32x4*)(p + 4);
+                  rt[e] = frsq((((s0[0] + s0[1]) + (s0[2] + s0[3])) + ((s1[0] + s1[1]) + (s1[2] + s1[3]))) * (1.0f / DM) + NORM_EPS); } }
+          __syncthreads(); }
+        pg8::Epi5 E{(const LAS float*)(F.lds + RING_BYTES), WSP(bf16, WS_ACT)};
+        pg8::gemm_phase<pg8::Epi5, pg8::SchedPlain, true, true>(F.lds, DM, S, E);
         { const int nfull = S.tm.nwg % G;
           if (nfull > 0 && (int)blockIdx.x >= nfull) p5_tail_convert(F, nfull, G - nfull); else if (nfull == 0) p5_tail_convert(F, 0, G); }
         if (BOTH(7)) GRID_BAR();
```

New measurement: 1.114 ms. 5.9% less time.
